# Kernel tuning notes

Hardware: AMD Instinct MI355X
Metric: run time of the kernel (lower is better)

Reference implementation:

```python
"""Bidirectional hybrid encoder trunk: interleaved differential-attention / short-gated-conv layers, each followed by a gated ConvFFN.
Inputs: x (BATCH, SEQ, D_MODEL) float32, positions (BATCH, SEQ) int32, stacked per-layer parameters.
Output: (BATCH, SEQ, D_MODEL) after a final RMSNorm.
"""
import math
import jax, jax.numpy as jnp
from jax import lax


D_MODEL = 1024
BATCH = 32
SEQ = 2048
DEPTH = 2

N_MIXERS = 2
N_HEADS = 8
HEAD_DIM = 64
V_DIM = 2 * HEAD_DIM
Q_BLOCK = 128
ROPE_THETA = 10000.0
CONV_WIDTH = 3
D_FF = 2816
RMS_EPS = 1e-5
N_ATTN_LAYERS = (DEPTH + N_MIXERS - 1) // N_MIXERS
N_CONV_LAYERS = (DEPTH + N_MIXERS - 2) // N_MIXERS


def rms_norm(x, g):
    xf = x.astype(jnp.float32)
    y = xf * lax.rsqrt(jnp.mean(xf * xf, axis=-1, keepdims=True) + RMS_EPS)
    return (y * g.astype(jnp.float32)).astype(x.dtype)


def dwconv3(x, w):
    xp = jnp.pad(x, ((0, 0), (1, 1), (0, 0)))
    return xp[:, :-2] * w[0] + xp[:, 1:-1] * w[1] + xp[:, 2:] * w[2]


def rotary_cos_sin(positions, dim):
    inv_freq = ROPE_THETA ** (-jnp.arange(0, dim, 2, dtype=jnp.float32) / dim)
    ang = positions.astype(jnp.float32)[..., None] * inv_freq
    return jnp.cos(ang), jnp.sin(ang)


def apply_rotary(x, cos, sin):
    x1, x2 = jnp.split(x.astype(jnp.float32), 2, axis=-1)
    c = cos[:, :, None, :]
    s = sin[:, :, None, :]
    return jnp.concatenate([x1 * c - x2 * s, x2 * c + x1 * s], axis=-1).astype(x.dtype)


def diff_attention(h, positions, w_qkv, lq1, lk1, lq2, lk2, subln_g, w_o, lambda_init):
    B, S, _ = h.shape
    q, k, v = jnp.split(h @ w_qkv, 3, axis=-1)
    q = q.reshape(B, S, 2 * N_HEADS, HEAD_DIM)
    k = k.reshape(B, S, 2 * N_HEADS, HEAD_DIM)
    v = v.reshape(B, S, N_HEADS, V_DIM)
    cos, sin = rotary_cos_sin(positions, HEAD_DIM)
    q = apply_rotary(q, cos, sin) * (HEAD_DIM ** -0.5)
    k = apply_rotary(k, cos, sin)
    q = q.reshape(B, S, N_HEADS, 2, HEAD_DIM)
    k = k.reshape(B, S, N_HEADS, 2, HEAD_DIM)
    lq1f, lk1f = lq1.astype(jnp.float32), lk1.astype(jnp.float32)
    lq2f, lk2f = lq2.astype(jnp.float32), lk2.astype(jnp.float32)
    lam = jnp.exp(jnp.sum(lq1f * lk1f)) - jnp.exp(jnp.sum(lq2f * lk2f)) + lambda_init
    nb = S // Q_BLOCK
    qb = q.reshape(B, nb, Q_BLOCK, N_HEADS, 2, HEAD_DIM).transpose(1, 0, 2, 3, 4, 5)

    def attend(q_blk):
        s = jnp.einsum('bqhcd,bkhcd->bhcqk', q_blk, k, preferred_element_type=jnp.float32)
        p = jax.nn.softmax(s, axis=-1)
        a = p[:, :, 0] - lam * p[:, :, 1]
        return jnp.einsum('bhqk,bkhe->bqhe', a.astype(v.dtype), v)

    o = lax.map(attend, qb)
    o = o.transpose(1, 0, 2, 3, 4).reshape(B, S, N_HEADS, V_DIM)
    o = rms_norm(o, subln_g) * (1.0 - lambda_init)
    return o.reshape(B, S, N_HEADS * V_DIM) @ w_o


def short_conv_mixer(h, w_in, conv_w, w_out):
    b, c, u = jnp.split(h @ w_in, 3, axis=-1)
    return (b * dwconv3(c * u, conv_w)) @ w_out


def conv_ffn(h, w_up, conv_w, conv_b, w_down):
    u = dwconv3(h @ w_up, conv_w) + conv_b
    gate, val = jnp.split(u, 2, axis=-1)
    return (jax.nn.silu(gate) * val) @ w_down


def setup_inputs(seed: int = 0) -> dict:
    key = jax.random.key(seed)
    ks = jax.random.split(key, 24)

    def nrm(k, shape, scale):
        return jax.random.normal(k, shape, dtype=jnp.float32) * scale

    NA, NC, L = N_ATTN_LAYERS, N_CONV_LAYERS, DEPTH
    x = nrm(ks[0], (BATCH, SEQ, D_MODEL), 1.0)
    positions = jnp.broadcast_to(jnp.arange(SEQ, dtype=jnp.int32), (BATCH, SEQ))
    return {
        'x': x,
        'positions': positions,
        'attn_norm_g': 1.0 + nrm(ks[1], (NA, D_MODEL), 0.02),
        'attn_w_qkv': nrm(ks[2], (NA, D_MODEL, 3 * D_MODEL), D_MODEL ** -0.5),
        'attn_lambda_q1': nrm(ks[3], (NA, HEAD_DIM), 0.1),
        'attn_lambda_k1': nrm(ks[4], (NA, HEAD_DIM), 0.1),
        'attn_lambda_q2': nrm(ks[5], (NA, HEAD_DIM), 0.1),
        'attn_lambda_k2': nrm(ks[6], (NA, HEAD_DIM), 0.1),
        'attn_subln_g': 1.0 + nrm(ks[7], (NA, V_DIM), 0.02),
        'attn_w_o': nrm(ks[8], (NA, D_MODEL, D_MODEL), D_MODEL ** -0.5),
        'conv_norm_g': 1.0 + nrm(ks[9], (NC, D_MODEL), 0.02),
        'conv_w_in': nrm(ks[10], (NC, D_MODEL, 3 * D_MODEL), D_MODEL ** -0.5),
        'conv_w': nrm(ks[11], (NC, CONV_WIDTH, D_MODEL), CONV_WIDTH ** -0.5),
        'conv_w_out': nrm(ks[12], (NC, D_MODEL, D_MODEL), D_MODEL ** -0.5),
        'ffn_norm_g': 1.0 + nrm(ks[13], (L, D_MODEL), 0.02),
        'ffn_w_up': nrm(ks[14], (L, D_MODEL, 2 * D_FF), D_MODEL ** -0.5),
        'ffn_conv_w': nrm(ks[15], (L, CONV_WIDTH, 2 * D_FF), CONV_WIDTH ** -0.5),
        'ffn_conv_b': nrm(ks[16], (L, 2 * D_FF), 0.02),
        'ffn_w_down': nrm(ks[17], (L, D_FF, D_MODEL), D_FF ** -0.5),
        'final_norm_g': 1.0 + nrm(ks[18], (D_MODEL,), 0.02),
    }


def reference(x, positions, attn_norm_g, attn_w_qkv, attn_lambda_q1, attn_lambda_k1, attn_lambda_q2, attn_lambda_k2, attn_subln_g, attn_w_o, conv_norm_g, conv_w_in, conv_w, conv_w_out, ffn_norm_g, ffn_w_up, ffn_conv_w, ffn_conv_b, ffn_w_down, final_norm_g):
    for i in range(DEPTH):
        if i % N_MIXERS == 0:
            a = i // N_MIXERS
            lambda_init = 0.8 - 0.6 * math.exp(-0.3 * i)
            h = rms_norm(x, attn_norm_g[a])
            x = x + diff_attention(h, positions, attn_w_qkv[a], attn_lambda_q1[a], attn_lambda_k1[a],
                                   attn_lambda_q2[a], attn_lambda_k2[a], attn_subln_g[a], attn_w_o[a],
                                   lambda_init)
        else:
            c = i // N_MIXERS
            h = rms_norm(x, conv_norm_g[c])
            x = x + short_conv_mixer(h, conv_w_in[c], conv_w[c], conv_w_out[c])
        h = rms_norm(x, ffn_norm_g[i])
        x = x + conv_ffn(h, ffn_w_up[i], ffn_conv_w[i], ffn_conv_b[i], ffn_w_down[i])
    return rms_norm(x, final_norm_g)
```

## Files before the change

kernel.hip:

```cpp
#include <hip/hip_runtime.h>
#include <hip/hip_cooperative_groups.h>
#include <cstdio>
#include <cstdint>
namespace pg8 {
#define PG8_LAS __attribute__((address_space(3)))
typedef unsigned short bf16_t;
typedef short bf16x8 __attribute__((ext_vector_type(8)));
typedef float f32x4 __attribute__((ext_vector_type(4)));
typedef unsigned u32x4 __attribute__((ext_vector_type(4)));
constexpr int BM = 256, BK = 64, HALF = 128, HTB = HALF * BK * 2  , STAGE_BYTES = 8 * HTB, NXCD = 8, WGM = 8;

__host__ __device__ __forceinline__ int lds_byte(int r, int c) { const int st = (r >> 4) * 2 + (c >> 5), rr = r & 15, cc = c & 31, ob = rr * 64 + cc * 2; return st * 1024 + (ob ^ (((ob >> 9) & 1) << 5)); }
__host__ __device__ __forceinline__ void stage_rc(int b, int& R, int& C) { const int st = b / 1024, sb = b % 1024, swz = sb ^ (((sb >> 9) & 1) << 5); R = (st >> 1) * 16 + swz / 64; C = (st & 1) * 32 + (swz % 64) / 2; }
__host__ __device__ __forceinline__ int perm32(int rho) { const int n = rho >> 4, i = rho & 15; return 8 * (i >> 2) + 4 * n + (i & 3); }

struct Unit { int pm, pn; };
struct Gemm { const bf16_t* A; const bf16_t* Bt; int M, N, K; };

struct StaticOrder {
    int nM, nN, nwg, G, c;
    __host__ __device__ void init(int M, int N, int G_, int c_) { nM = M / BM; nN = N / BM; nwg = nM * nN; G = G_; c = c_; }
    __host__ __device__ bool next(int i, Unit& u) const {
        const long L = (long)i * G + c; if (L >= nwg) return false;
        int wgid = (int)L; { const int q = nwg / NXCD, r = nwg % NXCD, xcd = wgid % NXCD, off = wgid / NXCD; wgid = (xcd < r ? xcd * (q + 1) : r * (q + 1) + (xcd - r) * q) + off; }
        const int nig = WGM * nN, gid = wgid / nig, fm = gid * WGM, gsz = (nM - fm) < WGM ? (nM - fm) : WGM;
        u.pm = fm + ((wgid % nig) % gsz); u.pn = (wgid % nig) / gsz; return true;
    }
    __device__ __forceinline__ void a_ready(const Unit&) const {}
    __device__ __forceinline__ void done(const Unit&) const {}
};

__device__ __forceinline__ unsigned cvt_pk_bf16(float lo, float hi) { unsigned r; asm volatile("v_cvt_pk_bf16_f32 %0, %1, %2" : "=v"(r) : "v"(lo), "v"(hi)); return r; }
typedef float f32x2 __attribute__((ext_vector_type(2)));

__device__ __forceinline__ float row_rstd(const float* ssq, int row) {
    const f32x4* p = (const f32x4*)(ssq + (size_t)row * 16);
    const f32x4 a = p[0], b = p[1], c = p[2], d = p[3];
    const float s = (((a[0] + a[1]) + (a[2] + a[3])) + ((b[0] + b[1]) + (b[2] + b[3]))) + (((c[0] + c[1]) + (c[2] + c[3])) + ((d[0] + d[1]) + (d[2] + d[3])));
    return __builtin_amdgcn_rsqf(s * (1.0f / 1024.0f) + 1e-5f);
}
__device__ __forceinline__ void rows_rstd(const float* ssq, int row0, int fq, float (&rs)[2][4]) {
    f32x4 p[2][4];
#pragma unroll
    for (int ai = 0; ai < 2; ++ai)
#pragma unroll
        for (int m = 0; m < 4; ++m) p[ai][m] = *(const f32x4*)(ssq + (size_t)(row0 + ai * HALF + m * 16) * 16 + 4 * fq);
#pragma unroll
    for (int ai = 0; ai < 2; ++ai)
#pragma unroll
        for (int m = 0; m < 4; ++m) { float s = (p[ai][m][0] + p[ai][m][1]) + (p[ai][m][2] + p[ai][m][3]); s += __shfl_xor(s, 16); s += __shfl_xor(s, 32);
            rs[ai][m] = __builtin_amdgcn_rsqf(s * (1.0f / 1024.0f) + 1e-5f); }
}
struct EpiRope {
    static constexpr bool PERM = true, AFTER_DRAIN = false;
    bf16_t* Q; bf16_t* K; bf16_t* V; const float* ssq; const float* tcos; const float* tsin; float qscale;
    __device__ __forceinline__ void operator()(const f32x4 (&acc)[2][2][4][2], const Unit& u, int wr, int wc, int fr, int fq) const {
        const int t = u.pn >> 2;
        const int colt = (u.pn & 3) * BM + wc * 32 + 8 * fq;
        const int row0 = u.pm * BM + wr * 64 + fr;
        const int fi = 4 * ((wc & 1) * 4 + fq);
        float rs[2][4]; rows_rstd(ssq, row0, fq, rs);
        if (t < 2) {
            bf16_t* base = (t == 0) ? Q : K; const float sc = (t == 0) ? qscale : 1.f;
#pragma unroll
            for (int ai = 0; ai < 2; ++ai) {
                f32x4 c4[4], s4[4];
#pragma unroll
                for (int m = 0; m < 4; ++m) { const int row = row0 + ai * HALF + m * 16; c4[m] = *(const f32x4*)(tcos + (size_t)row * 32 + fi); s4[m] = *(const f32x4*)(tsin + (size_t)row * 32 + fi); }
#pragma unroll
                for (int m = 0; m < 4; ++m) {
                    const int row = row0 + ai * HALF + m * 16;
                    const float k = rs[ai][m] * sc;
                    bf16_t* rowp = base + (size_t)row * 1024 + colt;
#pragma unroll
                    for (int bj = 0; bj < 2; ++bj) {
                        const f32x4 x1 = acc[ai][bj][m][0] * k, x2 = acc[ai][bj][m][1] * k;
                        const f32x4 y1 = x1 * c4[m] - x2 * s4[m], y2 = x2 * c4[m] + x1 * s4[m];
                        u32x4 w; w.x = cvt_pk_bf16(y1[0], y1[1]); w.y = cvt_pk_bf16(y1[2], y1[3]); w.z = cvt_pk_bf16(y2[0], y2[1]); w.w = cvt_pk_bf16(y2[2], y2[3]);
                        *(u32x4*)(rowp + bj * HALF) = w;
                    }
                }
            }
        } else {
#pragma unroll
            for (int ai = 0; ai < 2; ++ai)
#pragma unroll
                for (int m = 0; m < 4; ++m) {
                    const int row = row0 + ai * HALF + m * 16;
                    const float k = rs[ai][m];
                    bf16_t* rowp = V + (size_t)row * 1024 + colt;
#pragma unroll
                    for (int bj = 0; bj < 2; ++bj) {
                        const f32x4 v0 = acc[ai][bj][m][0] * k, v1 = acc[ai][bj][m][1] * k;
                        u32x4 w; w.x = cvt_pk_bf16(v0[0], v0[1]); w.y = cvt_pk_bf16(v0[2], v0[3]); w.z = cvt_pk_bf16(v1[0], v1[1]); w.w = cvt_pk_bf16(v1[2], v1[3]);
                        *(u32x4*)(rowp + bj * HALF) = w;
                    }
                }
        }
    }
};
struct EpiScale {
    static constexpr bool PERM = true, AFTER_DRAIN = false;
    bf16_t* O; int ldc; const float* ssq; int row_off;
    __device__ __forceinline__ void operator()(const f32x4 (&acc)[2][2][4][2], const Unit& u, int wr, int wc, int fr, int fq) const {
        const int row0 = u.pm * BM + wr * 64 + fr, col0 = u.pn * BM + wc * 32 + 8 * fq;
        float rs[2][4]; rows_rstd(ssq, row_off + row0, fq, rs);
#pragma unroll
        for (int ai = 0; ai < 2; ++ai)
#pragma unroll
            for (int m = 0; m < 4; ++m) {
                const int row = row0 + ai * HALF + m * 16;
                const float k = rs[ai][m];
                bf16_t* rowp = O + (size_t)row * ldc + col0;
#pragma unroll
                for (int bj = 0; bj < 2; ++bj) {
                    const f32x4 v0 = acc[ai][bj][m][0] * k, v1 = acc[ai][bj][m][1] * k;
                    u32x4 w; w.x = cvt_pk_bf16(v0[0], v0[1]); w.y = cvt_pk_bf16(v0[2], v0[3]); w.z = cvt_pk_bf16(v1[0], v1[1]); w.w = cvt_pk_bf16(v1[2], v1[3]);
                    *(u32x4*)(rowp + bj * HALF) = w;
                }
            }
    }
};
template <bool BASE_F32> struct EpiRes {
    static constexpr bool PERM = true, AFTER_DRAIN = false;
    const float* basef; bf16_t* xb; float* ssq_out;
    __device__ __forceinline__ void operator()(const f32x4 (&acc)[2][2][4][2], const Unit& u, int wr, int wc, int fr, int fq) const {
        const int row0 = u.pm * BM + wr * 64 + fr, col0 = u.pn * BM + wc * 32 + 8 * fq;
#pragma unroll
        for (int ai = 0; ai < 2; ++ai) {
            f32x4 bf[BASE_F32 ? 4 : 1][2][2]; u32x4 bb[BASE_F32 ? 1 : 4][2];
#pragma unroll
            for (int m = 0; m < 4; ++m) { const size_t off = (size_t)(row0 + ai * HALF + m * 16) * 1024 + col0;
#pragma unroll
                for (int bj = 0; bj < 2; ++bj) {
                    if constexpr (BASE_F32) { bf[m][bj][0] = *(const f32x4*)(basef + off + bj * HALF); bf[m][bj][1] = *(const f32x4*)(basef + off + bj * HALF + 4); }
                    else bb[m][bj] = *(const u32x4*)(xb + off + bj * HALF); } }
#pragma unroll
            for (int m = 0; m < 4; ++m) {
                const int row = row0 + ai * HALF + m * 16; const size_t off = (size_t)row * 1024 + col0; float ss = 0.f;
#pragma unroll
                for (int bj = 0; bj < 2; ++bj) {
                    f32x4 b0, b1;
                    if constexpr (BASE_F32) { b0 = bf[m][bj][0]; b1 = bf[m][bj][1]; }
                    else { const u32x4 w = bb[m][bj];
                        b0 = (f32x4){__builtin_bit_cast(float, w.x << 16), __builtin_bit_cast(float, w.x & 0xffff0000u), __builtin_bit_cast(float, w.y << 16), __builtin_bit_cast(float, w.y & 0xffff0000u)};
                        b1 = (f32x4){__builtin_bit_cast(float, w.z << 16), __builtin_bit_cast(float, w.z & 0xffff0000u), __builtin_bit_cast(float, w.w << 16), __builtin_bit_cast(float, w.w & 0xffff0000u)}; }
                    const f32x4 o0 = b0 + acc[ai][bj][m][0], o1 = b1 + acc[ai][bj][m][1];
                    ss += ((o0[0] * o0[0] + o0[1] * o0[1]) + (o0[2] * o0[2] + o0[3] * o0[3])) + ((o1[0] * o1[0] + o1[1] * o1[1]) + (o1[2] * o1[2] + o1[3] * o1[3]));
                    u32x4 w; w.x = cvt_pk_bf16(o0[0], o0[1]); w.y = cvt_pk_bf16(o0[2], o0[3]); w.z = cvt_pk_bf16(o1[0], o1[1]); w.w = cvt_pk_bf16(o1[2], o1[3]);
                    *(u32x4*)(xb + off + bj * HALF) = w;
                }
                ss += __shfl_xor(ss, 16); ss += __shfl_xor(ss, 32);
                if (fq == 0) ssq_out[(size_t)row * 16 + u.pn * 4 + wc] = ss;
            }
        }
    }
};
struct EpiNull {
    static constexpr bool PERM = true, AFTER_DRAIN = false;
    float* sink;
    __device__ __forceinline__ void operator()(const f32x4 (&acc)[2][2][4][2], const Unit& u, int wr, int wc, int fr, int fq) const {
        float s = 0.f;
#pragma unroll
        for (int ai = 0; ai < 2; ++ai)
#pragma unroll
            for (int bj = 0; bj < 2; ++bj)
#pragma unroll
                for (int m = 0; m < 4; ++m)
#pragma unroll
                    for (int n = 0; n < 2; ++n) s += (acc[ai][bj][m][n][0] + acc[ai][bj][m][n][1]) + (acc[ai][bj][m][n][2] + acc[ai][bj][m][n][3]);
        if (s == 1.2345678e30f) sink[0] = s;
    }
};
template <class Epi, class Sched, bool ALIGN_EPI = false, bool SP2 = false>
__device__ __forceinline__ void gemm_phase(PG8_LAS unsigned char* lds, const Gemm g, const Sched& S, const Epi& E) {
    int tid = threadIdx.x; asm volatile("" : "+v"(tid));
    const int wid = __builtin_amdgcn_readfirstlane(tid >> 6), lane = tid & 63, wr = wid >> 2, wc = wid & 3, fr = lane & 15, fq = lane >> 4;
    const int K = g.K, nt = K / BK;
    unsigned voffA[2], voffB[2];
#pragma unroll
    for (int i = 0; i < 2; ++i) { int R, C; stage_rc(tid * 16 + i * 8192, R, C); const int Rb = Epi::PERM ? ((R & ~31) + perm32(R & 31)) : R;
        voffA[i] = (unsigned)(R * K + C) * 2u; voffB[i] = (unsigned)(Rb * K + C) * 2u; }
    const size_t kstep = (size_t)(BK * 2);
    const size_t hstep = (size_t)HALF * K * 2;
    const size_t tstep = 2 * hstep;
    const unsigned ldsw = (unsigned)wid * 1024u;
    const int aoff = lds_byte(wr * 64 + fr, fq * 8), boff = lds_byte(wc * 32 + fr, fq * 8);
#define PG8_SA(b, h) (((b) * 2 + (h)) * HTB)
#define PG8_SB(b, h) ((4 + (b) * 2 + (h)) * HTB)
#define PG8_STAGE(bufoff, gbase, voff) do { _Pragma("unroll") for (int _i = 0; _i < 2; ++_i) \
        __builtin_amdgcn_global_load_lds((const unsigned*)((const char*)(gbase) + (voff)[_i]), (PG8_LAS unsigned*)(lds + (bufoff) + ldsw + _i * 8192), 16, 0, 0); } while (0)
#define PG8_LDA(dst, b, h) do { _Pragma("unroll") for (int m = 0; m < 4; ++m) _Pragma("unroll") for (int k = 0; k < 2; ++k) dst[m][k] = *(const PG8_LAS bf16x8*)(lds + PG8_SA(b, h) + aoff + m * 2048 + k * 1024); } while (0)
#define PG8_LDB(dst, b, h) do { _Pragma("unroll") for (int n = 0; n < 2; ++n) _Pragma("unroll") for (int k = 0; k < 2; ++k) dst[n][k] = *(const PG8_LAS bf16x8*)(lds + PG8_SB(b, h) + boff + n * 2048 + k * 1024); } while (0)
#define PG8_MMA(ai, bj, At, Bt) do { __builtin_amdgcn_s_setprio(1); _Pragma("unroll") for (int m = 0; m < 4; ++m) _Pragma("unroll") for (int n = 0; n < 2; ++n) _Pragma("unroll") for (int k = 0; k < 2; ++k) \
        acc[ai][bj][m][n] = __builtin_amdgcn_mfma_f32_16x16x32_bf16(Bt[n][k], At[m][k], acc[ai][bj][m][n], 0, 0, 0); __builtin_amdgcn_s_setprio(0); } while (0)
#define PG8_WAIT_V(n) asm volatile("s_waitcnt vmcnt(" #n ")" ::: "memory")
#define PG8_WAIT_L(n) asm volatile("s_waitcnt lgkmcnt(" #n ")" ::: "memory")
#define PG8_BAR __builtin_amdgcn_s_barrier()
#define PG8_SCHED __builtin_amdgcn_sched_barrier(0)
    Unit cur, nxt; int ui = 0;
    if (!S.next(0, cur)) return;
    f32x4 acc[2][2][4][2];
#pragma unroll
    for (int a = 0; a < 2; ++a)
#pragma unroll
        for (int b = 0; b < 2; ++b)
#pragma unroll
            for (int m = 0; m < 4; ++m)
#pragma unroll
                for (int n = 0; n < 2; ++n) acc[a][b][m][n] = (f32x4){0.f, 0.f, 0.f, 0.f};
    bf16x8 At[4][2], B0[2][2], B1[2][2];
    const char* cA = (const char*)g.A + (size_t)cur.pm * tstep; const char* cB = (const char*)g.Bt + (size_t)cur.pn * tstep;
    S.a_ready(cur);
    if constexpr (SP2) {
        PG8_STAGE(PG8_SB(0, 0), cB, voffB); PG8_STAGE(PG8_SB(0, 1), cB + hstep, voffB); PG8_STAGE(PG8_SA(0, 0), cA, voffA); PG8_STAGE(PG8_SA(0, 1), cA + hstep, voffA);
        if (wr == 1) PG8_BAR;
        PG8_WAIT_V(2); PG8_BAR;
        PG8_STAGE(PG8_SB(1, 0), cB + kstep, voffB); PG8_STAGE(PG8_SA(1, 0), cA + kstep, voffA); PG8_STAGE(PG8_SB(1, 1), cB + hstep + kstep, voffB);
        PG8_WAIT_V(6); PG8_BAR;
    } else {
        PG8_STAGE(PG8_SB(0, 0), cB, voffB); PG8_STAGE(PG8_SA(0, 0), cA, voffA); PG8_STAGE(PG8_SB(0, 1), cB + hstep, voffB); PG8_STAGE(PG8_SA(0, 1), cA + hstep, voffA);
        if (wr == 1) PG8_BAR;
        PG8_WAIT_V(4); PG8_BAR;
        PG8_STAGE(PG8_SB(1, 0), cB + kstep, voffB); PG8_STAGE(PG8_SA(1, 0), cA + kstep, voffA); PG8_STAGE(PG8_SB(1, 1), cB + hstep + kstep, voffB);
        PG8_WAIT_V(6); PG8_BAR;
    }
    for (;;) {
        const bool has_next = S.next(ui + 1, nxt);
        const char* nA = has_next ? (const char*)g.A + (size_t)nxt.pm * tstep : cA; const char* nB = has_next ? (const char*)g.Bt + (size_t)nxt.pn * tstep : cB;
        for (int t = 0; t < nt; t += 2) {
            const bool last = (t == nt - 2);
            const char* a1 = cA + (size_t)(t + 1) * kstep;
            const char* a2 = last ? nA : cA + (size_t)(t + 2) * kstep; const char* b2 = last ? nB : cB + (size_t)(t + 2) * kstep;
            const char* a3 = a2 + kstep; const char* b3 = b2 + kstep;
            if (last && has_next) S.a_ready(nxt);
            if constexpr (SP2) {
            PG8_LDB(B0, 0, 0); PG8_LDB(B1, 0, 1); PG8_SCHED; PG8_LDA(At, 0, 0); PG8_STAGE(PG8_SA(1, 1), a1 + hstep, voffA);
            PG8_WAIT_V(8); PG8_WAIT_L(0); PG8_BAR; PG8_MMA(0, 0, At, B0); PG8_MMA(0, 1, At, B1); PG8_BAR; PG8_SCHED;
            PG8_LDA(At, 0, 1); PG8_STAGE(PG8_SB(0, 0), b2, voffB); PG8_STAGE(PG8_SB(0, 1), b2 + hstep, voffB); PG8_STAGE(PG8_SA(0, 0), a2, voffA);
            PG8_WAIT_V(8); PG8_WAIT_L(0); PG8_BAR; PG8_MMA(1, 0, At, B0); PG8_MMA(1, 1, At, B1); PG8_BAR; PG8_SCHED;
            PG8_LDB(B0, 1, 0); PG8_LDB(B1, 1, 1); PG8_SCHED; PG8_LDA(At, 1, 0); PG8_STAGE(PG8_SA(0, 1), a2 + hstep, voffA);
            PG8_WAIT_V(8); PG8_WAIT_L(0); PG8_BAR; PG8_MMA(0, 0, At, B0); PG8_MMA(0, 1, At, B1); PG8_BAR; PG8_SCHED;
            PG8_LDA(At, 1, 1); PG8_STAGE(PG8_SB(1, 0), b3, voffB); PG8_STAGE(PG8_SB(1, 1), b3 + hstep, voffB); PG8_STAGE(PG8_SA(1, 0), a3, voffA);
            PG8_WAIT_V(8); PG8_WAIT_L(0); PG8_BAR; PG8_MMA(1, 0, At, B0); PG8_MMA(1, 1, At, B1); PG8_BAR; PG8_SCHED;
            } else {
            PG8_LDB(B0, 0, 0); PG8_SCHED; PG8_LDA(At, 0, 0); PG8_STAGE(PG8_SA(1, 1), a1 + hstep, voffA);
            PG8_WAIT_L(8); PG8_BAR; PG8_WAIT_L(0); PG8_MMA(0, 0, At, B0); PG8_BAR; PG8_SCHED;
            PG8_LDB(B1, 0, 1); PG8_STAGE(PG8_SB(0, 0), b2, voffB);
            PG8_BAR; PG8_WAIT_L(0); PG8_MMA(0, 1, At, B1); PG8_BAR;
            PG8_LDA(At, 0, 1); PG8_STAGE(PG8_SA(0, 0), a2, voffA);
            PG8_BAR; PG8_WAIT_L(0); PG8_MMA(1, 0, At, B0); PG8_BAR; PG8_SCHED;
            PG8_STAGE(PG8_SB(0, 1), b2 + hstep, voffB);
            PG8_WAIT_V(6); PG8_BAR; PG8_MMA(1, 1, At, B1); PG8_BAR;
            PG8_LDB(B0, 1, 0); PG8_SCHED; PG8_LDA(At, 1, 0); PG8_STAGE(PG8_SA(0, 1), a2 + hstep, voffA);
            PG8_WAIT_L(8); PG8_BAR; PG8_WAIT_L(0); PG8_MMA(0, 0, At, B0); PG8_BAR; PG8_SCHED;
            PG8_LDB(B1, 1, 1); PG8_STAGE(PG8_SB(1, 0), b3, voffB);
            PG8_BAR; PG8_WAIT_L(0); PG8_MMA(0, 1, At, B1); PG8_BAR;
            PG8_LDA(At, 1, 1); PG8_STAGE(PG8_SA(1, 0), a3, voffA);
            PG8_BAR; PG8_WAIT_L(0); PG8_MMA(1, 0, At, B0); PG8_BAR; PG8_SCHED;
            PG8_STAGE(PG8_SB(1, 1), b3 + hstep, voffB);
            PG8_WAIT_V(6); PG8_BAR; PG8_MMA(1, 1, At, B1); PG8_BAR;
            }
        }
        if constexpr (ALIGN_EPI) { if (wr == 0) PG8_BAR; }
        if constexpr (!Epi::AFTER_DRAIN) { E(acc, cur, wr, wc, fr, fq); S.done(cur); }
        if (!has_next) break;
#pragma unroll
        for (int a = 0; a < 2; ++a)
#pragma unroll
            for (int b = 0; b < 2; ++b)
#pragma unroll
                for (int m = 0; m < 4; ++m)
#pragma unroll
                    for (int n = 0; n < 2; ++n) acc[a][b][m][n] = (f32x4){0.f, 0.f, 0.f, 0.f};
        cur = nxt; cA = nA; cB = nB; ++ui;
        if constexpr (ALIGN_EPI) { if (wr == 1) PG8_BAR; }
    }
    PG8_WAIT_V(0);
    if constexpr (!ALIGN_EPI) { if (wr == 0) PG8_BAR; }
    PG8_BAR;
    if constexpr (Epi::AFTER_DRAIN) { E.fused(acc, cur, wr, wc, fr, fq, lds, wid, lane); S.done(cur); }
#undef PG8_SA
#undef PG8_SB
#undef PG8_STAGE
#undef PG8_LDA
#undef PG8_LDB
#undef PG8_MMA
#undef PG8_WAIT_V
#undef PG8_WAIT_L
#undef PG8_BAR
#undef PG8_SCHED
}
}

namespace att {
typedef unsigned short bf16_t;
using bf16x8 = __attribute__((ext_vector_type(8))) short;
using s16x4  = __attribute__((ext_vector_type(4))) short;
using f32x16 = __attribute__((ext_vector_type(16))) float;
using u32x4  = __attribute__((ext_vector_type(4))) unsigned;
using f32x4a = __attribute__((ext_vector_type(4))) float;
constexpr int DV = 128, DQK = 64, NW = 8, QBLK = 32, KVBLK = 64, LD = 1024, SEQ = 2048;
constexpr int SHM_V = KVBLK * DV * 2, SHM_K = KVBLK * DQK * 2, OFF_V = 0, OFF_K = 2 * SHM_V, OFF_WS = OFF_K + 2 * SHM_K, SHM_TOTAL = OFF_WS + NW * 64 * 4;
constexpr float THR2 = 11.5f;
#define AKSW(row, colB) ((row) * 128 + ((colB) ^ ((((row) >> 1) & 7) << 4)))
#define ASBAR() __builtin_amdgcn_sched_barrier(0)
__device__ __forceinline__ int crow(int r, int hi) { return (r & 3) + 8 * (r >> 2) + 4 * hi; }
__device__ __forceinline__ unsigned cvtpk(float lo, float hi) { unsigned r; asm volatile("v_cvt_pk_bf16_f32 %0, %1, %2" : "=v"(r) : "v"(lo), "v"(hi)); return r; }

__device__ __forceinline__ void partialSM(f32x16& p0, f32x16& p1, float& m_reg, float& mn, float& alpha) {
  float pmax = p0[0];
#pragma unroll
  for (int r = 1; r < 16; ++r) pmax = fmaxf(pmax, p0[r]);
#pragma unroll
  for (int r = 0; r < 16; ++r) pmax = fmaxf(pmax, p1[r]);
  { auto rr = __builtin_amdgcn_permlane32_swap(__float_as_uint(pmax), __float_as_uint(pmax), false, false);
    pmax = fmaxf(__uint_as_float(rr[0]), __uint_as_float(rr[1])); }
  if (__builtin_expect(__all(pmax - m_reg <= THR2), 1)) { mn = m_reg; alpha = 1.f; }
  else { mn = fmaxf(m_reg, pmax); alpha = __builtin_amdgcn_exp2f(m_reg - mn); m_reg = mn; }
#pragma unroll
  for (int r = 0; r < 16; ++r) p0[r] = p0[r] - mn;
#pragma unroll
  for (int r = 0; r < 16; ++r) p1[r] = p1[r] - mn;
#pragma unroll
  for (int r = 0; r < 16; ++r) p0[r] = __builtin_amdgcn_exp2f(p0[r]);
}
__device__ __forceinline__ void finishSM(f32x16& p0, f32x16& p1, float alpha, float& l_reg, bf16x8& pa0, bf16x8& pa1, bf16x8& pa2, bf16x8& pa3) {
#pragma unroll
  for (int r = 0; r < 16; ++r) p1[r] = __builtin_amdgcn_exp2f(p1[r]);
  float ps = 0;
#pragma unroll
  for (int r = 0; r < 16; ++r) ps += p0[r];
#pragma unroll
  for (int r = 0; r < 16; ++r) ps += p1[r];
  { auto rr = __builtin_amdgcn_permlane32_swap(__float_as_uint(ps), __float_as_uint(ps), false, false);
    ps = __uint_as_float(rr[0]) + __uint_as_float(rr[1]); }
  l_reg = l_reg * alpha + ps;
#define APK4(P, BASE, OUT) do { unsigned a0 = cvtpk(P[BASE + 0], P[BASE + 1]), a1 = cvtpk(P[BASE + 2], P[BASE + 3]);   \
    unsigned b0 = cvtpk(P[BASE + 4], P[BASE + 5]), b1 = cvtpk(P[BASE + 6], P[BASE + 7]);                              \
    auto r0 = __builtin_amdgcn_permlane32_swap(a0, b0, false, false); auto r1 = __builtin_amdgcn_permlane32_swap(a1, b1, false, false); \
    u32x4 w = {r0[0], r1[0], r0[1], r1[1]}; OUT = *reinterpret_cast<bf16x8*>(&w); } while (0)
  APK4(p0, 0, pa0); APK4(p0, 8, pa1); APK4(p1, 0, pa2); APK4(p1, 8, pa3);
#undef APK4
}
__device__ __forceinline__ void qkt(f32x16& p0, f32x16& p1, const char* Ks, const bf16x8* qr, int r32, int hi) {
  p0 = f32x16{}; p1 = f32x16{};
#pragma unroll
  for (int d0 = 0; d0 < 4; ++d0) { const int cb = d0 * 32 + hi * 16;
    const bf16x8 b0 = *reinterpret_cast<const bf16x8*>(Ks + AKSW(r32, cb));
    const bf16x8 b1 = *reinterpret_cast<const bf16x8*>(Ks + AKSW(32 + r32, cb));
    p0 = __builtin_amdgcn_mfma_f32_32x32x16_bf16(b0, qr[d0], p0, 0, 0, 0);
    p1 = __builtin_amdgcn_mfma_f32_32x32x16_bf16(b1, qr[d0], p1, 0, 0, 0); }
}
__device__ __forceinline__ int v_st(int k, int c) { const int kk = (k & ~0xC) | ((k & 4) << 1) | ((k & 8) >> 1); return ((kk >> 3) * 4 + (c >> 5)) * 512 + ((kk & 7) * 32 + (c & 31)) * 2; }
__device__ __forceinline__ int v_rd_base(int lane) { return ((lane & 3) << 3) | (((lane >> 2) & 3) << 6) | (((lane >> 4) & 1) << 5) | (((lane >> 5) & 1) << 8); }
constexpr int v_rd_off(int d0, int ks, int half) { return d0 * 512 + ks * 4096 + half * 2048; }
template <int OFF> __device__ __forceinline__ s16x4 tr_read(int vb) {
  s16x4 r; asm volatile("ds_read_b64_tr_b16 %0, %1 offset:%2" : "=&v"(r) : "v"(vb), "i"(OFF) : "memory"); return r;
}
template <int D0> __device__ __forceinline__ void pv_one(f32x16& od, int vb, bf16x8 pa0, bf16x8 pa1, bf16x8 pa2, bf16x8 pa3) {
  const s16x4 l0 = tr_read<v_rd_off(D0, 0, 0)>(vb), h0 = tr_read<v_rd_off(D0, 0, 1)>(vb), l1 = tr_read<v_rd_off(D0, 1, 0)>(vb), h1 = tr_read<v_rd_off(D0, 1, 1)>(vb);
  const s16x4 l2 = tr_read<v_rd_off(D0, 2, 0)>(vb), h2 = tr_read<v_rd_off(D0, 2, 1)>(vb), l3 = tr_read<v_rd_off(D0, 3, 0)>(vb), h3 = tr_read<v_rd_off(D0, 3, 1)>(vb);
  asm volatile("s_waitcnt lgkmcnt(0)" ::: "memory"); ASBAR();
#define APK(L, H) (bf16x8){L[0], L[1], L[2], L[3], H[0], H[1], H[2], H[3]}
  od = __builtin_amdgcn_mfma_f32_32x32x16_bf16(pa0, APK(l0, h0), od, 0, 0, 0);
  od = __builtin_amdgcn_mfma_f32_32x32x16_bf16(pa1, APK(l1, h1), od, 0, 0, 0);
  od = __builtin_amdgcn_mfma_f32_32x32x16_bf16(pa2, APK(l2, h2), od, 0, 0, 0);
  od = __builtin_amdgcn_mfma_f32_32x32x16_bf16(pa3, APK(l3, h3), od, 0, 0, 0);
#undef APK
}
__device__ __forceinline__ void pv_d0(f32x16* o, int vb, bf16x8 pa0, bf16x8 pa1, bf16x8 pa2, bf16x8 pa3) {
  pv_one<0>(o[0], vb, pa0, pa1, pa2, pa3); pv_one<1>(o[1], vb, pa0, pa1, pa2, pa3); pv_one<2>(o[2], vb, pa0, pa1, pa2, pa3); pv_one<3>(o[3], vb, pa0, pa1, pa2, pa3);
}

__device__ __forceinline__ void attn_pass(const bf16_t* __restrict__ Qb, const bf16_t* __restrict__ Kh, const bf16_t* __restrict__ Vh, char* lds, f32x16 (&o)[4]) {
  int tid = threadIdx.x; asm volatile("" : "+v"(tid));
  const int wid = tid >> 6, lane = tid & 63, r32 = lane & 31, hi = lane >> 5;
  char* V_lds = lds + OFF_V; char* K_lds = lds + OFF_K;
  float* ws = (float*)(lds + OFF_WS) + wid * 64; float* li_l = ws; float* al_l = ws + 32;
  float m_reg = -1e30f, l_reg = 0; bf16x8 qr[4];
#pragma unroll
  for (int d = 0; d < 4; ++d) o[d] = f32x16{};
  const bf16_t* Qw = Qb + (long)(wid * QBLK + r32) * LD + hi * 8;
#pragma unroll
  for (int d0 = 0; d0 < 4; ++d0) qr[d0] = *reinterpret_cast<const bf16x8*>(Qw + d0 * 16);
  const int sr = tid >> 4, sc = (tid & 15) * 8, vst0 = v_st(sr, sc), vst1 = v_st(32 + sr, sc);
  const int kr = tid >> 3, kc = (tid & 7) * 8, kst = AKSW(kr, kc * 2);
  const int vb0 = (int)(uintptr_t)V_lds + v_rd_base(lane);
  bf16x8 vsA0, vsA1, ksA, vsB0, vsB1, ksB;
#define ASLOAD(S, k0) do { vs##S##0 = *reinterpret_cast<const bf16x8*>(&Vh[(long)((k0) + sr) * LD + sc]); vs##S##1 = *reinterpret_cast<const bf16x8*>(&Vh[(long)((k0) + 32 + sr) * LD + sc]); \
    ks##S = *reinterpret_cast<const bf16x8*>(&Kh[(long)((k0) + kr) * LD + kc]); } while (0)
#define ASWRITE(b, S) do { *(bf16x8*)(V_lds + (b) * SHM_V + vst0) = vs##S##0; *(bf16x8*)(V_lds + (b) * SHM_V + vst1) = vs##S##1; *(bf16x8*)(K_lds + (b) * SHM_K + kst) = ks##S; } while (0)
#define ASWAIT() asm volatile("s_waitcnt vmcnt(3)" ::: "memory")
#define ARESC(a) do { if (__any((a) < 1.f)) { if (hi == 0) al_l[r32] = (a); asm volatile("s_waitcnt lgkmcnt(0)" ::: "memory"); \
    _Pragma("unroll") for (int d = 0; d < 4; ++d) _Pragma("unroll") for (int r = 0; r < 16; ++r) o[d][r] *= al_l[crow(r, hi)]; } } while (0)
  f32x16 pA0, pA1, pB0, pB1; float mnA, mnB, alA, alB; bf16x8 pa0, pa1, pa2, pa3; constexpr int NT = SEQ / KVBLK;
  ASLOAD(A, 0); asm volatile("s_waitcnt vmcnt(0)" ::: "memory"); ASWRITE(0, A); __syncthreads();
  qkt(pA0, pA1, K_lds, qr, r32, hi); partialSM(pA0, pA1, m_reg, mnA, alA);
  ASLOAD(B, KVBLK); ASLOAD(A, 2 * KVBLK);
  ASWAIT(); ASWRITE(1, B); __syncthreads();
  for (int j = 1; j + 1 < NT; j += 2) {
    ASBAR(); qkt(pB0, pB1, K_lds + SHM_K, qr, r32, hi);
    finishSM(pA0, pA1, alA, l_reg, pa0, pa1, pa2, pa3); ASBAR();
    ASLOAD(B, (j + 2) * KVBLK); ASBAR();
    pv_d0(o, vb0, pa0, pa1, pa2, pa3); partialSM(pB0, pB1, m_reg, mnB, alB);
    __syncthreads(); ASWAIT(); ASWRITE(0, A);
    ARESC(alB); __syncthreads();
    ASBAR(); qkt(pA0, pA1, K_lds, qr, r32, hi);
    finishSM(pB0, pB1, alB, l_reg, pa0, pa1, pa2, pa3); ASBAR();
    if (j + 3 < NT) ASLOAD(A, (j + 3) * KVBLK); ASBAR();
    pv_d0(o, vb0 + SHM_V, pa0, pa1, pa2, pa3); partialSM(pA0, pA1, m_reg, mnA, alA);
    __syncthreads(); ASWAIT(); ASWRITE(1, B);
    ARESC(alA); __syncthreads();
  }
  ASBAR(); qkt(pB0, pB1, K_lds + SHM_K, qr, r32, hi);
  finishSM(pA0, pA1, alA, l_reg, pa0, pa1, pa2, pa3); ASBAR();
  pv_d0(o, vb0, pa0, pa1, pa2, pa3); partialSM(pB0, pB1, m_reg, mnB, alB);
  __syncthreads(); ARESC(alB);
  finishSM(pB0, pB1, alB, l_reg, pa0, pa1, pa2, pa3); ASBAR();
  pv_d0(o, vb0 + SHM_V, pa0, pa1, pa2, pa3);
  if (hi == 0) li_l[r32] = l_reg; asm volatile("s_waitcnt lgkmcnt(0)" ::: "memory");
#pragma unroll
  for (int r = 0; r < 16; ++r) { const float rl = __builtin_amdgcn_rcpf(li_l[crow(r, hi)]);
#pragma unroll
    for (int d = 0; d < 4; ++d) o[d][r] *= rl; }
  __syncthreads();
#undef ASLOAD
#undef ASWRITE
#undef ASWAIT
#undef ARESC
}

__device__ __forceinline__ void attn_unit(int b, int h, int qb, const bf16_t* Q, const bf16_t* K, const bf16_t* V, bf16_t* O, float* stash,
                                          float lam, const float* subg, float osc, char* lds) {
  const long rowbase = (long)b * SEQ, q0 = (long)qb * 256;
  const bf16_t* Qb = Q + (rowbase + q0) * LD + h * 128; const bf16_t* Kh = K + rowbase * LD + h * 128; const bf16_t* Vh = V + rowbase * LD + h * 128;
#pragma unroll 1
  for (int c = 0; c < 2; ++c) {
    f32x16 o[4];
    attn_pass(Qb + c * 64, Kh + c * 64, Vh, lds, o);
    int zz = 0; asm volatile("" : "+v"(zz));
    const int tid = (int)threadIdx.x + zz, wid = tid >> 6, lane = tid & 63, r32 = lane & 31, hi = lane >> 5;
    f32x4a* st = (f32x4a*)(stash + ((size_t)blockIdx.x * 512 + tid) * 64);
    if (c == 0) {
#pragma unroll
      for (int d = 0; d < 4; ++d)
#pragma unroll
        for (int q = 0; q < 4; ++q) st[d * 4 + q] = (f32x4a){o[d][4 * q], o[d][4 * q + 1], o[d][4 * q + 2], o[d][4 * q + 3]};
    } else {
      float g4[4];
#pragma unroll
      for (int d = 0; d < 4; ++d) g4[d] = subg[32 * d + r32] * osc;
      bf16_t* Ow = O + (rowbase + q0 + wid * QBLK) * LD + h * 128 + r32;
#pragma unroll
      for (int q = 0; q < 4; ++q) {
        f32x4a s4[4];
#pragma unroll
        for (int d = 0; d < 4; ++d) s4[d] = st[d * 4 + q];
#pragma unroll
        for (int j = 0; j < 4; ++j) { const int r = 4 * q + j;
          float e[4];
#pragma unroll
          for (int d = 0; d < 4; ++d) e[d] = s4[d][j] - lam * o[d][r];
          float ss = (e[0] * e[0] + e[1] * e[1]) + (e[2] * e[2] + e[3] * e[3]);
          ss += __shfl_xor(ss, 1); ss += __shfl_xor(ss, 2); ss += __shfl_xor(ss, 4); ss += __shfl_xor(ss, 8); ss += __shfl_xor(ss, 16);
          const float rs = __builtin_amdgcn_rsqf(ss * (1.0f / 128.0f) + 1e-5f);
          const int orow = crow(r, hi);
#pragma unroll
          for (int d = 0; d < 4; ++d) Ow[(long)orow * LD + d * 32] = (bf16_t)(cvtpk(e[d] * rs * g4[d], 0.f) & 0xffffu);
        }
      }
    }
  }
}
#undef AKSW
#undef ASBAR
}

namespace cg = cooperative_groups;
#define LAS __attribute__((address_space(3)))
typedef unsigned short bf16;
typedef unsigned v4u __attribute__((ext_vector_type(4)));
typedef float f32x4 __attribute__((ext_vector_type(4)));
typedef short bf16x8 __attribute__((ext_vector_type(8)));
constexpr int NWAVES = 8, NTHR = 512;
constexpr int BATCH = 32, SEQ = 2048, D = 1024, M = BATCH * SEQ, FF = 2816, FF2 = 2 * FF, NH = 8;
constexpr int MH = M / 2;
constexpr size_t MiB = 1u << 20;
constexpr size_t WS_WQKV = 0, WS_WO = 6 * MiB, WS_WIN = 8 * MiB, WS_WOUT = 14 * MiB, WS_WUP0 = 16 * MiB, WS_WUP1 = 27 * MiB, WS_WDN0 = 38 * MiB, WS_WDN1 = 44 * MiB;
constexpr size_t WS_COS = 64 * MiB, WS_SIN = 72 * MiB;
constexpr size_t WS_SSQ = 80 * MiB, SSQ_BYTES = 4 * MiB;
constexpr size_t WS_XB = 104 * MiB;
constexpr size_t WS_R = 232 * MiB;
constexpr size_t WS_Q = WS_R, WS_K = WS_R + 128 * MiB, WS_V = WS_R + 256 * MiB, WS_O = WS_R + 384 * MiB;
constexpr size_t WS_G = WS_R, WS_U = WS_R + 352 * MiB;
constexpr size_t WS_STASH = 936 * MiB;
constexpr size_t WS_END = 1000 * MiB;
constexpr int LDS_BYTES = 147456;
static_assert(att::SHM_TOTAL <= 131072, "attention LDS");

__device__ __forceinline__ unsigned f2bf(float f) { unsigned u = __builtin_bit_cast(unsigned, f); return (u + 0x7fffu + ((u >> 16) & 1u)) >> 16; }
__device__ __forceinline__ unsigned pk2(float lo, float hi) { return f2bf(lo) | (f2bf(hi) << 16); }
__device__ __forceinline__ float bflo(unsigned w) { return __builtin_bit_cast(float, w << 16); }
__device__ __forceinline__ float bfhi(unsigned w) { return __builtin_bit_cast(float, w & 0xffff0000u); }
__device__ __forceinline__ float wave_sum(float v) {
#pragma unroll
    for (int o = 1; o < 64; o <<= 1) v += __shfl_xor(v, o);
    return v;
}
__device__ __forceinline__ int dest_row(int mode, int n) {
    if (mode == 1 && n < 2048) { const int d = n & 63, dd = d & 31; return (n & ~63) + 8 * (dd >> 2) + (dd & 3) + ((d >> 5) << 2); }
    return n;
}
__device__ __forceinline__ void transpose_item(const float* W, int K, int N, bf16* WT, const float* gk, int mode, LAS float* scr, int item, int lane) {
    const int nblk = N / 32, kb = item / nblk, nb = item % nblk, k0 = 64 * kb, n0 = 32 * nb;
#pragma unroll 8
    for (int i = 0; i < 32; ++i) { const int kk = 2 * i + (lane >> 5); const float g = gk ? gk[k0 + kk] : 1.f; scr[kk * 33 + (lane & 31)] = W[(size_t)(k0 + kk) * N + n0 + (lane & 31)] * g; }
    asm volatile("s_waitcnt lgkmcnt(0)" ::: "memory");
    const int c = lane & 7;
#pragma unroll
    for (int j = 0; j < 4; ++j) { const int n = (lane >> 3) + 8 * j; const LAS float* s = scr + (8 * c) * 33 + n;
        v4u o; o.x = pk2(s[0 * 33], s[1 * 33]); o.y = pk2(s[2 * 33], s[3 * 33]); o.z = pk2(s[4 * 33], s[5 * 33]); o.w = pk2(s[6 * 33], s[7 * 33]);
        *(v4u*)(WT + (size_t)dest_row(mode, n0 + n) * K + k0 + 8 * c) = o; }
    asm volatile("s_waitcnt lgkmcnt(0)" ::: "memory");
}
__device__ __forceinline__ void sincos_cw(float a, float& s, float& c) {
    const float kf = rintf(a * 0.63661977236758134f); const int k = (int)kf;
    float r = fmaf(kf, -1.5703125f, a); r = fmaf(kf, -4.837512969970703125e-4f, r); r = fmaf(kf, -7.54978995489188216e-8f, r);
    const float z = r * r;
    const float sp = fmaf(r * z, fmaf(z, fmaf(z, -1.9515295891e-4f, 8.3321608736e-3f), -1.6666654611e-1f), r);
    const float cp = fmaf(z * z, fmaf(z, fmaf(z, 2.443315711809948e-5f, -1.388731625493765e-3f), 4.166664568298827e-2f), fmaf(z, -0.5f, 1.0f));
    const float ss = (k & 1) ? cp : sp, cc = (k & 1) ? sp : cp;
    s = (k & 2) ? -ss : ss; c = ((k + 1) & 2) ? -cc : cc;
}

struct Args {
    const float* x; const int* pos;
    const float *attn_g, *w_qkv, *lq1, *lk1, *lq2, *lk2, *subg, *w_o, *conv_g, *w_in, *conv_w, *w_out, *ffn_g, *w_up, *ffn_cw, *ffn_cb, *w_dn, *fin_g;
    float* out; unsigned char* ws;
};

__device__ __forceinline__ void ffn_ew_phase(const bf16* U, bf16* G, const float* cw, const float* cb, int gtid, int nthreads) {
    constexpr int TC = 32, NFC = FF / 8, NITEM = (MH / TC) * NFC;
    for (int it = gtid; it < NITEM; it += nthreads) {
        const int fc = it % NFC, tc = it / NFC, t0 = tc * TC, f0 = fc * 8;
        float wg[3][8], wv[3][8], bg[8], bv[8];
#pragma unroll
        for (int j = 0; j < 3; ++j)
#pragma unroll
            for (int h = 0; h < 2; ++h) { const f32x4 a = *(const f32x4*)(cw + (size_t)j * FF2 + f0 + 4 * h), b = *(const f32x4*)(cw + (size_t)j * FF2 + FF + f0 + 4 * h);
#pragma unroll
                for (int e = 0; e < 4; ++e) { wg[j][4 * h + e] = a[e]; wv[j][4 * h + e] = b[e]; } }
#pragma unroll
        for (int h = 0; h < 2; ++h) { const f32x4 a = *(const f32x4*)(cb + f0 + 4 * h), b = *(const f32x4*)(cb + FF + f0 + 4 * h);
#pragma unroll
            for (int e = 0; e < 4; ++e) { bg[4 * h + e] = a[e]; bv[4 * h + e] = b[e]; } }
        const bf16* up = U + (size_t)t0 * FF2 + f0;
        const v4u zero = {0u, 0u, 0u, 0u};
        v4u pg, pv, cg_, cv, ng, nv;
        if (t0 % SEQ == 0) { pg = zero; pv = zero; } else { pg = *(const v4u*)(up - FF2); pv = *(const v4u*)(up - FF2 + FF); }
        cg_ = *(const v4u*)(up); cv = *(const v4u*)(up + FF);
#pragma unroll 4
        for (int i = 0; i < TC; ++i) {
            if (i == TC - 1 && (t0 + TC) % SEQ == 0) { ng = zero; nv = zero; } else { ng = *(const v4u*)(up + (size_t)(i + 1) * FF2); nv = *(const v4u*)(up + (size_t)(i + 1) * FF2 + FF); }
            v4u o;
#pragma unroll
            for (int q = 0; q < 4; ++q) {
                const float g0 = fmaf(wg[0][2 * q], bflo(pg[q]), fmaf(wg[1][2 * q], bflo(cg_[q]), fmaf(wg[2][2 * q], bflo(ng[q]), bg[2 * q])));
                const float g1 = fmaf(wg[0][2 * q + 1], bfhi(pg[q]), fmaf(wg[1][2 * q + 1], bfhi(cg_[q]), fmaf(wg[2][2 * q + 1], bfhi(ng[q]), bg[2 * q + 1])));
                const float v0 = fmaf(wv[0][2 * q], bflo(pv[q]), fmaf(wv[1][2 * q], bflo(cv[q]), fmaf(wv[2][2 * q], bflo(nv[q]), bv[2 * q])));
                const float v1 = fmaf(wv[0][2 * q + 1], bfhi(pv[q]), fmaf(wv[1][2 * q + 1], bfhi(cv[q]), fmaf(wv[2][2 * q + 1], bfhi(nv[q]), bv[2 * q + 1])));
                const float s0 = g0 * __builtin_amdgcn_rcpf(1.f + __builtin_amdgcn_exp2f(-1.4426950408889634f * g0));
                const float s1 = g1 * __builtin_amdgcn_rcpf(1.f + __builtin_amdgcn_exp2f(-1.4426950408889634f * g1));
                o[q] = pk2(s0 * v0, s1 * v1);
            }
            *(v4u*)(G + (size_t)(t0 + i) * FF + f0) = o;
            pg = cg_; pv = cv; cg_ = ng; cv = nv;
        }
    }
}
__device__ __forceinline__ void mixer_ew_phase(const bf16* R, bf16* Y, const float* cw, int gtid, int nthreads) {
    constexpr int TC = 32, NFC = D / 8, NITEM = (M / TC) * NFC;
    for (int it = gtid; it < NITEM; it += nthreads) {
        const int fc = it % NFC, tc = it / NFC, t0 = tc * TC, f0 = fc * 8;
        float w[3][8];
#pragma unroll
        for (int j = 0; j < 3; ++j)
#pragma unroll
            for (int h = 0; h < 2; ++h) { const f32x4 a = *(const f32x4*)(cw + (size_t)j * D + f0 + 4 * h);
#pragma unroll
                for (int e = 0; e < 4; ++e) w[j][4 * h + e] = a[e]; }
        const bf16* rp = R + (size_t)t0 * (3 * D) + f0;
        float p[8], c[8], n[8];
#define MIX_CU(dst, ptr) do { const v4u c_ = *(const v4u*)((ptr) + D), u_ = *(const v4u*)((ptr) + 2 * D); \
        _Pragma("unroll") for (int q = 0; q < 4; ++q) { dst[2 * q] = bflo(c_[q]) * bflo(u_[q]); dst[2 * q + 1] = bfhi(c_[q]) * bfhi(u_[q]); } } while (0)
        if (t0 % SEQ == 0) {
#pragma unroll
            for (int e = 0; e < 8; ++e) p[e] = 0.f;
        } else MIX_CU(p, rp - 3 * D);
        MIX_CU(c, rp);
#pragma unroll 4
        for (int i = 0; i < TC; ++i) {
            if (i == TC - 1 && (t0 + TC) % SEQ == 0) {
#pragma unroll
                for (int e = 0; e < 8; ++e) n[e] = 0.f;
            } else MIX_CU(n, rp + (size_t)(i + 1) * (3 * D));
            const v4u b_ = *(const v4u*)(rp + (size_t)i * (3 * D));
            v4u o;
#pragma unroll
            for (int q = 0; q < 4; ++q) {
                const float y0 = bflo(b_[q]) * fmaf(w[0][2 * q], p[2 * q], fmaf(w[1][2 * q], c[2 * q], w[2][2 * q] * n[2 * q]));
                const float y1 = bfhi(b_[q]) * fmaf(w[0][2 * q + 1], p[2 * q + 1], fmaf(w[1][2 * q + 1], c[2 * q + 1], w[2][2 * q + 1] * n[2 * q + 1]));
                o[q] = pk2(y0, y1);
            }
            *(v4u*)(Y + (size_t)(t0 + i) * D + f0) = o;
#pragma unroll
            for (int e = 0; e < 8; ++e) { p[e] = c[e]; c[e] = n[e]; }
        }
#undef MIX_CU
    }
}

#ifndef PROBE_ATTN
#define PROBE_ATTN 1
#endif
#ifndef PROBE_EW
#define PROBE_EW 1
#endif
#ifndef PROBE_QKV
#define PROBE_QKV 1
#endif
typedef const __attribute__((address_space(4))) Args* CArgs;
__device__ __forceinline__ CArgs get_args() { CArgs p = (CArgs)__builtin_amdgcn_kernarg_segment_ptr(); asm volatile("" : "+s"(p)); return p; }
#define WSP(off) (a->ws + (off))
#define WUP_T(l) ((bf16*)WSP(WS_WUP0 + (size_t)(l) * (WS_WUP1 - WS_WUP0)))
#define WDN_T(l) ((bf16*)WSP(WS_WDN0 + (size_t)(l) * (WS_WDN1 - WS_WDN0)))
#define SSQ(i) ((float*)WSP(WS_SSQ + (size_t)(i) * SSQ_BYTES))
#define GEO() int tid = threadIdx.x; asm volatile("" : "+v"(tid)); const int lane = tid & 63, wave = __builtin_amdgcn_readfirstlane(tid >> 6); const int G = gridDim.x, bx = blockIdx.x; \
    const int vcu = (G % 8 == 0) ? (bx % 8) * (G / 8) + bx / 8 : bx; const int gw = vcu * NWAVES + wave, NGW = G * NWAVES, gtid = bx * NTHR + tid, NT = G * NTHR; \
    (void)lane; (void)gw; (void)NGW; (void)gtid; (void)NT; (void)vcu

__global__ void __launch_bounds__(NTHR, 2) mega_fwd(Args a_unused) {
    extern __shared__ __attribute__((aligned(16))) unsigned char lds[];
    cg::grid_group grid = cg::this_grid();
    LAS unsigned char* ldsl = (LAS unsigned char*)lds;

    {
        CArgs a = get_args(); GEO();
        bf16* Wqkv_t = (bf16*)WSP(WS_WQKV); bf16* Wo_t = (bf16*)WSP(WS_WO); bf16* Win_t = (bf16*)WSP(WS_WIN); bf16* Wout_t = (bf16*)WSP(WS_WOUT);
        float* tcos = (float*)WSP(WS_COS); float* tsin = (float*)WSP(WS_SIN); bf16* XB = (bf16*)WSP(WS_XB);
        LAS float* scr = (LAS float*)(ldsl + wave * 16384);
        constexpr int I_QKV = (D / 64) * (3 * D / 32), I_O = (D / 64) * (D / 32), I_UP = (D / 64) * (FF2 / 32), I_DN = (FF / 64) * (D / 32);
        constexpr int NITEMS = 2 * I_QKV + 2 * I_O + 2 * I_UP + 2 * I_DN;
        for (int it = gw; it < NITEMS; it += NGW) {
            int r = it;
            if (r < I_QKV) { transpose_item(a->w_qkv, D, 3 * D, Wqkv_t, a->attn_g, 1, scr, r, lane); continue; } r -= I_QKV;
            if (r < I_QKV) { transpose_item(a->w_in, D, 3 * D, Win_t, a->conv_g, 0, scr, r, lane); continue; } r -= I_QKV;
            if (r < I_O) { transpose_item(a->w_o, D, D, Wo_t, nullptr, 0, scr, r, lane); continue; } r -= I_O;
            if (r < I_O) { transpose_item(a->w_out, D, D, Wout_t, nullptr, 0, scr, r, lane); continue; } r -= I_O;
            if (r < I_UP) { transpose_item(a->w_up, D, FF2, WUP_T(0), a->ffn_g, 0, scr, r, lane); continue; } r -= I_UP;
            if (r < I_UP) { transpose_item(a->w_up + (size_t)D * FF2, D, FF2, WUP_T(1), a->ffn_g + D, 0, scr, r, lane); continue; } r -= I_UP;
            if (r < I_DN) { transpose_item(a->w_dn, FF, D, WDN_T(0), nullptr, 0, scr, r, lane); continue; } r -= I_DN;
            transpose_item(a->w_dn + (size_t)FF * D, FF, D, WDN_T(1), nullptr, 0, scr, r, lane);
        }
        const int* pos = a->pos;
        for (int i = gtid; i < M * 32; i += NT) {
            const int d = i & 31; const float inv = __builtin_amdgcn_exp2f(-(float)d * (13.287712379549449f / 32.0f));
            float s, c; sincos_cw((float)pos[i >> 5] * inv, s, c); tcos[i] = c; tsin[i] = s;
        }
        const float* x = a->x; float* ssq0 = SSQ(0);
        for (int m = gw; m < M; m += NGW) {
            const f32x4* xr = (const f32x4*)(x + (size_t)m * D) + lane; float s = 0.f;
            unsigned long long* o8 = (unsigned long long*)(XB + (size_t)m * D) + lane;
#pragma unroll
            for (int j = 0; j < 4; ++j) { const f32x4 v = xr[64 * j]; s += (v.x * v.x + v.y * v.y) + (v.z * v.z + v.w * v.w);
                o8[64 * j] = (unsigned long long)pk2(v.x, v.y) | ((unsigned long long)pk2(v.z, v.w) << 32); }
            s = wave_sum(s);
            if (lane < 16) ssq0[(size_t)m * 16 + lane] = lane == 0 ? s : 0.f;
        }
    }
    grid.sync();

    {
        CArgs a = get_args();
        pg8::Gemm g{(bf16*)WSP(WS_XB), (bf16*)WSP(WS_WQKV), M, 3 * D, D}; pg8::StaticOrder S; S.init(M, 3 * D, gridDim.x, blockIdx.x);
        pg8::EpiRope E{(bf16*)WSP(WS_Q), (bf16*)WSP(WS_K), (bf16*)WSP(WS_V), SSQ(0), (float*)WSP(WS_COS), (float*)WSP(WS_SIN), 0.125f * 1.4426950408889634f};
        for (int rep = 0; rep < PROBE_QKV; ++rep) pg8::gemm_phase<pg8::EpiRope, pg8::StaticOrder, true, true>(ldsl, g, S, E);
#ifdef PROBE_KLOOP
        { pg8::EpiNull EN{(float*)WSP(WS_STASH)}; pg8::gemm_phase<pg8::EpiNull, pg8::StaticOrder, true, true>(ldsl, g, S, EN); }
#endif
    }
    grid.sync();
    {
        CArgs a = get_args(); GEO();
        const float lambda_init = 0.8f - 0.6f * 1.0f;
        const float s1 = wave_sum(a->lq1[lane] * a->lk1[lane]), s2 = wave_sum(a->lq2[lane] * a->lk2[lane]);
        const float lam = __expf(s1) - __expf(s2) + lambda_init;
        const bf16* Qb = (const bf16*)WSP(WS_Q); const bf16* Kb = (const bf16*)WSP(WS_K); const bf16* Vb = (const bf16*)WSP(WS_V); bf16* Ob = (bf16*)WSP(WS_O);
        float* stash = (float*)WSP(WS_STASH); const float* subg = a->subg;
#pragma unroll 1
        for (int rep = 0; rep < PROBE_ATTN; ++rep)
#pragma unroll 1
        for (int i = 0;; ++i) {
            const int id = i * G + vcu; if (id >= BATCH * NH * (SEQ / 256)) break;
            const int bh = id >> 3, qb = id & 7;
            att::attn_unit(bh >> 3, bh & 7, qb, Qb, Kb, Vb, Ob, stash, lam, subg, 1.0f - lambda_init, (char*)lds);
        }
    }
    grid.sync();
    {
        CArgs a = get_args();
        pg8::Gemm g{(bf16*)WSP(WS_O), (bf16*)WSP(WS_WO), M, D, D}; pg8::StaticOrder S; S.init(M, D, gridDim.x, blockIdx.x);
        pg8::EpiRes<true> E{a->x, (bf16*)WSP(WS_XB), SSQ(1)};
        pg8::gemm_phase<pg8::EpiRes<true>, pg8::StaticOrder, true, true>(ldsl, g, S, E);
    }
    grid.sync();
#pragma unroll 1
    for (int layer = 0; layer < 2; ++layer) {
        if (layer == 1) {
            {   CArgs a = get_args();
                pg8::Gemm g{(bf16*)WSP(WS_XB), (bf16*)WSP(WS_WIN), M, 3 * D, D}; pg8::StaticOrder S; S.init(M, 3 * D, gridDim.x, blockIdx.x);
                pg8::EpiScale E{(bf16*)WSP(WS_Q), 3 * D, SSQ(2), 0};
                pg8::gemm_phase<pg8::EpiScale, pg8::StaticOrder, true, true>(ldsl, g, S, E); }
            grid.sync();
            {   CArgs a = get_args(); GEO();
                mixer_ew_phase((const bf16*)WSP(WS_Q), (bf16*)WSP(WS_O), a->conv_w, gtid, NT); }
            grid.sync();
            {   CArgs a = get_args();
                pg8::Gemm g{(bf16*)WSP(WS_O), (bf16*)WSP(WS_WOUT), M, D, D}; pg8::StaticOrder S; S.init(M, D, gridDim.x, blockIdx.x);
                pg8::EpiRes<false> E{nullptr, (bf16*)WSP(WS_XB), SSQ(3)};
                pg8::gemm_phase<pg8::EpiRes<false>, pg8::StaticOrder, true, true>(ldsl, g, S, E); }
            grid.sync();
        }
#pragma unroll 1
        for (int hf = 0; hf < 2; ++hf) {
            {   CArgs a = get_args();
                pg8::Gemm g{(bf16*)WSP(WS_XB) + (size_t)hf * MH * D, WUP_T(layer), MH, FF2, D}; pg8::StaticOrder S; S.init(MH, FF2, gridDim.x, blockIdx.x);
                pg8::EpiScale E{(bf16*)WSP(WS_U), FF2, SSQ(layer == 0 ? 1 : 3), hf * MH};
                pg8::gemm_phase<pg8::EpiScale, pg8::StaticOrder, true, true>(ldsl, g, S, E); }
            grid.sync();
            {   CArgs a = get_args(); GEO();
                for (int rep = 0; rep < PROBE_EW; ++rep) ffn_ew_phase((const bf16*)WSP(WS_U), (bf16*)WSP(WS_G) + (size_t)hf * MH * FF, a->ffn_cw + (size_t)layer * 3 * FF2, a->ffn_cb + (size_t)layer * FF2, gtid, NT); }
            grid.sync();
        }
        {   CArgs a = get_args();
            pg8::Gemm g{(bf16*)WSP(WS_G), WDN_T(layer), M, D, FF}; pg8::StaticOrder S; S.init(M, D, gridDim.x, blockIdx.x);
            pg8::EpiRes<false> E{nullptr, (bf16*)WSP(WS_XB), SSQ(layer == 0 ? 2 : 4)};
            pg8::gemm_phase<pg8::EpiRes<false>, pg8::StaticOrder, true, true>(ldsl, g, S, E); }
        grid.sync();
    }
    {   CArgs a = get_args(); GEO();
        float* out = a->out; const float* fg = a->fin_g; const float* ssq4 = SSQ(4); const bf16* XB = (const bf16*)WSP(WS_XB);
        for (int m = gw; m < M; m += NGW) {
            const float rs = pg8::row_rstd(ssq4, m);
            const v4u* xr = (const v4u*)(XB + (size_t)m * D) + lane; f32x4* orow = (f32x4*)(out + (size_t)m * D) + 2 * lane; const f32x4* gr = (const f32x4*)fg + 2 * lane;
#pragma unroll
            for (int j = 0; j < 2; ++j) { const v4u w = xr[64 * j]; const f32x4 g0 = gr[128 * j], g1 = gr[128 * j + 1];
                orow[128 * j] = (f32x4){bflo(w.x), bfhi(w.x), bflo(w.y), bfhi(w.y)} * rs * g0; orow[128 * j + 1] = (f32x4){bflo(w.z), bfhi(w.z), bflo(w.w), bfhi(w.w)} * rs * g1; }
        }
    }
}

extern "C" void kernel_launch(void* const* d_in, const int* in_sizes, int n_in, void* d_out, int out_size, void* d_ws, size_t ws_size, hipStream_t stream) {
    static int grid = 0;
    if (grid == 0) {
        if (n_in != 20 || in_sizes[0] != M * D || out_size != M * D || ws_size < WS_END) { fprintf(stderr, "kernel_launch: shape mismatch n_in %d in0 %d out %d ws %zu\n", n_in, n_in > 0 ? in_sizes[0] : -1, out_size, ws_size); grid = -1; return; }
        int dev = 0, cus = 0, per_cu = 0;
        if (hipGetDevice(&dev) != hipSuccess || hipDeviceGetAttribute(&cus, hipDeviceAttributeMultiprocessorCount, dev) != hipSuccess) { grid = -1; return; }
        if (hipFuncSetAttribute((const void*)mega_fwd, hipFuncAttributeMaxDynamicSharedMemorySize, LDS_BYTES) != hipSuccess) { fprintf(stderr, "kernel_launch: hipFuncSetAttribute failed\n"); grid = -1; return; }
        if (hipOccupancyMaxActiveBlocksPerMultiprocessor(&per_cu, (const void*)mega_fwd, NTHR, LDS_BYTES) != hipSuccess || per_cu < 1) { fprintf(stderr, "kernel_launch: occupancy query says %d\n", per_cu); per_cu = 1; }
        (void)hipGetLastError();
        grid = cus;
    }
    if (grid < 0) return;
    Args a{};
    a.x = (const float*)d_in[0]; a.pos = (const int*)d_in[1];
    a.attn_g = (const float*)d_in[2]; a.w_qkv = (const float*)d_in[3]; a.lq1 = (const float*)d_in[4]; a.lk1 = (const float*)d_in[5]; a.lq2 = (const float*)d_in[6]; a.lk2 = (const float*)d_in[7];
    a.subg = (const float*)d_in[8]; a.w_o = (const float*)d_in[9]; a.conv_g = (const float*)d_in[10]; a.w_in = (const float*)d_in[11]; a.conv_w = (const float*)d_in[12]; a.w_out = (const float*)d_in[13];
    a.ffn_g = (const float*)d_in[14]; a.w_up = (const float*)d_in[15]; a.ffn_cw = (const float*)d_in[16]; a.ffn_cb = (const float*)d_in[17]; a.w_dn = (const float*)d_in[18]; a.fin_g = (const float*)d_in[19];
    a.out = (float*)d_out; a.ws = (unsigned char*)d_ws;
    void* args[] = {&a};
    const hipError_t e = hipLaunchCooperativeKernel((const void*)mega_fwd, dim3(grid), dim3(NTHR), args, LDS_BYTES, stream);
    if (e != hipSuccess) fprintf(stderr, "kernel_launch: cooperative launch failed: %s (grid %d)\n", hipGetErrorString(e), grid);
}
```

Baseline: 5.713 ms.

## Fuse FFN depthwise conv and SiLU gating into up-projection GEMM epilogue

Fuses the FFN's 3-tap depthwise conv, bias, SiLU and gating into the up-projection GEMM epilogue. It permutes the up-weight columns so each tile holds matching gate and value columns, and shifts neighbour rows with DPP and LDS. Tile-boundary rows are saved to HU/HP scratch and patched before the down-projection GEMM. This removes the full U intermediate round trip, the separate elementwise phase, the half-batch split and two grid syncs. It also swaps shuffle reductions for ds_swizzle/bpermute and adds scheduling barriers, at the cost of more epilogue register pressure and tricky boundary logic.

```diff
diff --git a/kernel.hip b/kernel.hip
--- a/kernel.hip
+++ b/kernel.hip
@@ -2,6 +2,17 @@
 #include <hip/hip_cooperative_groups.h>
 #include <cstdio>
 #include <cstdint>
+
+template <int MASK> __device__ __forceinline__ float lane_xor_add(float x) {
+    if constexpr (MASK == 32) {
+        int l = (int)__builtin_amdgcn_mbcnt_hi(~0u, __builtin_amdgcn_mbcnt_lo(~0u, 0u)); asm volatile("" : "+v"(l));
+        return x + __builtin_bit_cast(float, __builtin_amdgcn_ds_bpermute((l ^ 32) << 2, __builtin_bit_cast(int, x))); }
+    else return x + __builtin_bit_cast(float, __builtin_amdgcn_ds_swizzle(__builtin_bit_cast(int, x), (MASK << 10) | 0x1F));
+}
+#ifndef DPP_PREV
+#define DPP_PREV 0x121
+#define DPP_NEXT 0x12F
+#endif
 namespace pg8 {
 #define PG8_LAS __attribute__((address_space(3)))
 typedef unsigned short bf16_t;
@@ -48,7 +59,7 @@
 #pragma unroll
     for (int ai = 0; ai < 2; ++ai)
 #pragma unroll
-        for (int m = 0; m < 4; ++m) { float s = (p[ai][m][0] + p[ai][m][1]) + (p[ai][m][2] + p[ai][m][3]); s += __shfl_xor(s, 16); s += __shfl_xor(s, 32);
+        for (int m = 0; m < 4; ++m) { float s = (p[ai][m][0] + p[ai][m][1]) + (p[ai][m][2] + p[ai][m][3]); s = lane_xor_add<16>(s); s = lane_xor_add<32>(s);
             rs[ai][m] = __builtin_amdgcn_rsqf(s * (1.0f / 1024.0f) + 1e-5f); }
 }
 struct EpiRope {
@@ -63,24 +74,27 @@
         if (t < 2) {
             bf16_t* base = (t == 0) ? Q : K; const float sc = (t == 0) ? qscale : 1.f;
 #pragma unroll
-            for (int ai = 0; ai < 2; ++ai) {
-                f32x4 c4[4], s4[4];
-#pragma unroll
-                for (int m = 0; m < 4; ++m) { const int row = row0 + ai * HALF + m * 16; c4[m] = *(const f32x4*)(tcos + (size_t)row * 32 + fi); s4[m] = *(const f32x4*)(tsin + (size_t)row * 32 + fi); }
-#pragma unroll
-                for (int m = 0; m < 4; ++m) {
-                    const int row = row0 + ai * HALF + m * 16;
-                    const float k = rs[ai][m] * sc;
-                    bf16_t* rowp = base + (size_t)row * 1024 + colt;
-#pragma unroll
-                    for (int bj = 0; bj < 2; ++bj) {
-                        const f32x4 x1 = acc[ai][bj][m][0] * k, x2 = acc[ai][bj][m][1] * k;
-                        const f32x4 y1 = x1 * c4[m] - x2 * s4[m], y2 = x2 * c4[m] + x1 * s4[m];
-                        u32x4 w; w.x = cvt_pk_bf16(y1[0], y1[1]); w.y = cvt_pk_bf16(y1[2], y1[3]); w.z = cvt_pk_bf16(y2[0], y2[1]); w.w = cvt_pk_bf16(y2[2], y2[3]);
-                        *(u32x4*)(rowp + bj * HALF) = w;
+            for (int ai = 0; ai < 2; ++ai)
+#pragma unroll
+                for (int mh = 0; mh < 2; ++mh) {
+                    f32x4 c4[2], s4[2];
+#pragma unroll
+                    for (int mm = 0; mm < 2; ++mm) { const int row = row0 + ai * HALF + (2 * mh + mm) * 16; c4[mm] = *(const f32x4*)(tcos + (size_t)row * 32 + fi); s4[mm] = *(const f32x4*)(tsin + (size_t)row * 32 + fi); }
+#pragma unroll
+                    for (int mm = 0; mm < 2; ++mm) {
+                        const int m = 2 * mh + mm, row = row0 + ai * HALF + m * 16;
+                        const float k = rs[ai][m] * sc;
+                        bf16_t* rowp = base + (size_t)row * 1024 + colt;
+#pragma unroll
+                        for (int bj = 0; bj < 2; ++bj) {
+                            const f32x4 x1 = acc[ai][bj][m][0] * k, x2 = acc[ai][bj][m][1] * k;
+                            const f32x4 y1 = x1 * c4[mm] - x2 * s4[mm], y2 = x2 * c4[mm] + x1 * s4[mm];
+                            u32x4 w; w.x = cvt_pk_bf16(y1[0], y1[1]); w.y = cvt_pk_bf16(y1[2], y1[3]); w.z = cvt_pk_bf16(y2[0], y2[1]); w.w = cvt_pk_bf16(y2[2], y2[3]);
+                            *(u32x4*)(rowp + bj * HALF) = w;
+                        }
                     }
+                    __builtin_amdgcn_sched_barrier(0);
                 }
-            }
         } else {
 #pragma unroll
             for (int ai = 0; ai < 2; ++ai)
@@ -150,8 +164,84 @@
                     u32x4 w; w.x = cvt_pk_bf16(o0[0], o0[1]); w.y = cvt_pk_bf16(o0[2], o0[3]); w.z = cvt_pk_bf16(o1[0], o1[1]); w.w = cvt_pk_bf16(o1[2], o1[3]);
                     *(u32x4*)(xb + off + bj * HALF) = w;
                 }
-                ss += __shfl_xor(ss, 16); ss += __shfl_xor(ss, 32);
+                ss = lane_xor_add<16>(ss); ss = lane_xor_add<32>(ss);
                 if (fq == 0) ssq_out[(size_t)row * 16 + u.pn * 4 + wc] = ss;
+            }
+        }
+    }
+};
+__device__ __forceinline__ float dpp_ror1_f(float x) { return __builtin_bit_cast(float, __builtin_amdgcn_update_dpp(0, __builtin_bit_cast(int, x), DPP_PREV, 0xF, 0xF, false)); }
+__device__ __forceinline__ float dpp_ror15_f(float x) { return __builtin_bit_cast(float, __builtin_amdgcn_update_dpp(0, __builtin_bit_cast(int, x), DPP_NEXT, 0xF, 0xF, false)); }
+__device__ __forceinline__ f32x4 dpp_ror1(f32x4 v) { f32x4 r; r.x = dpp_ror1_f(v.x); r.y = dpp_ror1_f(v.y); r.z = dpp_ror1_f(v.z); r.w = dpp_ror1_f(v.w); return r; }
+__device__ __forceinline__ f32x4 dpp_ror15(f32x4 v) { f32x4 r; r.x = dpp_ror15_f(v.x); r.y = dpp_ror15_f(v.y); r.z = dpp_ror15_f(v.z); r.w = dpp_ror15_f(v.w); return r; }
+__device__ __forceinline__ f32x4 sel4(bool c, f32x4 a, f32x4 b) { return (f32x4){c ? a[0] : b[0], c ? a[1] : b[1], c ? a[2] : b[2], c ? a[3] : b[3]}; }
+__device__ __forceinline__ float silu_f(float g) { return g * __builtin_amdgcn_rcpf(1.f + __builtin_amdgcn_exp2f(-1.4426950408889634f * g)); }
+struct EpiFfn {
+    static constexpr bool PERM = true, AFTER_DRAIN = false;
+    bf16_t* G; const float* ssq; const float* cw; const float* cb; float* HU; float* HP; PG8_LAS unsigned char* ex;
+    __device__ __forceinline__ void operator()(f32x4 (&acc)[2][2][4][2], const Unit& u, int wr, int wc, int fr_in, int fq_in) const {
+        typedef unsigned u32x2e __attribute__((ext_vector_type(2)));
+        int t_ = threadIdx.x; asm volatile("" : "+v"(t_)); const int fr = t_ & 15, fq = (t_ >> 4) & 3; (void)fr_in; (void)fq_in;
+        constexpr int FFc = 2816, FF2c = 5632;
+        const int row0 = u.pm * BM + wr * 64 + fr;
+        const bool is_first = (fr == 0), is_last = (fr == 15);
+#pragma unroll
+        for (int ai = 0; ai < 2; ++ai) {
+            f32x4 p[4];
+#pragma unroll
+            for (int m = 0; m < 4; ++m) p[m] = *(const f32x4*)(ssq + (size_t)(row0 + ai * HALF + m * 16) * 16 + 4 * fq);
+#pragma unroll
+            for (int m = 0; m < 4; ++m) { float s = (p[m][0] + p[m][1]) + (p[m][2] + p[m][3]); s = lane_xor_add<16>(s); s = lane_xor_add<32>(s);
+                const float r = __builtin_amdgcn_rsqf(s * (1.0f / 1024.0f) + 1e-5f);
+#pragma unroll
+                for (int bj = 0; bj < 2; ++bj)
+#pragma unroll
+                    for (int n = 0; n < 2; ++n) acc[ai][bj][m][n] = acc[ai][bj][m][n] * r; }
+        }
+        PG8_LAS float* EX = (PG8_LAS float*)ex;
+        const int cj = wc * 32 + 8 * fq;
+#pragma unroll
+        for (int ai = 0; ai < 2; ++ai)
+#pragma unroll
+            for (int bj = 0; bj < 2; ++bj)
+#pragma unroll
+                for (int n = 0; n < 2; ++n) {
+                    if (is_first) *(PG8_LAS f32x4*)(EX + ((ai * 2 + wr) * 2 + 0) * 256 + bj * 128 + cj + 4 * n) = acc[ai][bj][0][n];
+                    if (is_last)  *(PG8_LAS f32x4*)(EX + ((ai * 2 + wr) * 2 + 1) * 256 + bj * 128 + cj + 4 * n) = acc[ai][bj][3][n];
+                }
+        asm volatile("s_waitcnt lgkmcnt(0)" ::: "memory"); __builtin_amdgcn_s_barrier(); asm volatile("" ::: "memory");
+        const int f0 = u.pn * 128 + wc * 32 + 8 * fq;
+        const f32x4 zero4 = {0.f, 0.f, 0.f, 0.f};
+#pragma unroll
+        for (int ai = 0; ai < 2; ++ai) {
+            const int g = ai * 2 + wr;
+#pragma unroll
+            for (int bj = 0; bj < 2; ++bj) {
+#pragma unroll
+                for (int n = 0; n < 2; ++n) {
+                    f32x4 wgt[4];
+#pragma unroll
+                    for (int j = 0; j < 3; ++j) wgt[j] = *(const f32x4*)(cw + (size_t)j * FF2c + n * FFc + f0 + 4 * bj);
+                    wgt[3] = *(const f32x4*)(cb + n * FFc + f0 + 4 * bj);
+                    const f32x4 hp = (g == 0) ? zero4 : *(const PG8_LAS f32x4*)(EX + ((g - 1) * 2 + 1) * 256 + bj * 128 + cj + 4 * n);
+                    const f32x4 hn = (g == 3) ? zero4 : *(const PG8_LAS f32x4*)(EX + ((g + 1) * 2 + 0) * 256 + bj * 128 + cj + 4 * n);
+                    f32x4 r1p = hp, r15c = dpp_ror15(acc[ai][bj][0][n]);
+#pragma unroll
+                    for (int m = 0; m < 4; ++m) {
+                        const f32x4 X = acc[ai][bj][m][n];
+                        const f32x4 r1m = dpp_ror1(X);
+                        const f32x4 prev = sel4(is_first, r1p, r1m); r1p = r1m;
+                        const f32x4 r15n = (m < 3) ? dpp_ror15(acc[ai][bj][m < 3 ? m + 1 : 3][n]) : hn;
+                        const f32x4 next = sel4(is_last, r15n, r15c); r15c = r15n;
+                        const f32x4 Y = wgt[0] * prev + (wgt[1] * X + (wgt[2] * next + wgt[3]));
+                        if (m == 0) { if (g == 0 && is_first) { int co = cj; asm volatile("" : "+v"(co)); const size_t hb = ((size_t)u.pm * 2 + 0) * FF2c + u.pn * 256 + bj * 128 + co + 4 * n; *(f32x4*)(HU + hb) = X; *(f32x4*)(HP + hb) = Y; } }
+                        if (m == 3) { if (g == 3 && is_last) { int co = cj; asm volatile("" : "+v"(co)); const size_t hb = ((size_t)u.pm * 2 + 1) * FF2c + u.pn * 256 + bj * 128 + co + 4 * n; *(f32x4*)(HU + hb) = X; *(f32x4*)(HP + hb) = Y; } }
+                        if (n == 0) acc[ai][bj][m][0] = (f32x4){silu_f(Y[0]), silu_f(Y[1]), silu_f(Y[2]), silu_f(Y[3])};
+                        else { const f32x4 o = acc[ai][bj][m][0] * Y; u32x2e w; w.x = cvt_pk_bf16(o[0], o[1]); w.y = cvt_pk_bf16(o[2], o[3]);
+                            *(u32x2e*)(G + (size_t)(row0 + ai * HALF + m * 16) * FFc + f0 + 4 * bj) = w; }
+                    }
+                    __builtin_amdgcn_sched_barrier(0);
+                }
             }
         }
     }
@@ -314,7 +404,7 @@
   for (int r = 1; r < 16; ++r) pmax = fmaxf(pmax, p0[r]);
 #pragma unroll
   for (int r = 0; r < 16; ++r) pmax = fmaxf(pmax, p1[r]);
-  { auto rr = __builtin_amdgcn_permlane32_swap(__float_as_uint(pmax), __float_as_uint(pmax), false, false);
+  { unsigned xa = __float_as_uint(pmax), xb; asm volatile("v_mov_b32 %0, %1" : "=v"(xb) : "v"(xa)); auto rr = __builtin_amdgcn_permlane32_swap(xa, xb, false, false);
     pmax = fmaxf(__uint_as_float(rr[0]), __uint_as_float(rr[1])); }
   if (__builtin_expect(__all(pmax - m_reg <= THR2), 1)) { mn = m_reg; alpha = 1.f; }
   else { mn = fmaxf(m_reg, pmax); alpha = __builtin_amdgcn_exp2f(m_reg - mn); m_reg = mn; }
@@ -333,8 +423,7 @@
   for (int r = 0; r < 16; ++r) ps += p0[r];
 #pragma unroll
   for (int r = 0; r < 16; ++r) ps += p1[r];
-  { auto rr = __builtin_amdgcn_permlane32_swap(__float_as_uint(ps), __float_as_uint(ps), false, false);
-    ps = __uint_as_float(rr[0]) + __uint_as_float(rr[1]); }
+  ps = lane_xor_add<32>(ps);
   l_reg = l_reg * alpha + ps;
 #define APK4(P, BASE, OUT) do { unsigned a0 = cvtpk(P[BASE + 0], P[BASE + 1]), a1 = cvtpk(P[BASE + 2], P[BASE + 3]);   \
     unsigned b0 = cvtpk(P[BASE + 4], P[BASE + 5]), b1 = cvtpk(P[BASE + 6], P[BASE + 7]);                              \
@@ -463,7 +552,7 @@
 #pragma unroll
           for (int d = 0; d < 4; ++d) e[d] = s4[d][j] - lam * o[d][r];
           float ss = (e[0] * e[0] + e[1] * e[1]) + (e[2] * e[2] + e[3] * e[3]);
-          ss += __shfl_xor(ss, 1); ss += __shfl_xor(ss, 2); ss += __shfl_xor(ss, 4); ss += __shfl_xor(ss, 8); ss += __shfl_xor(ss, 16);
+          ss = lane_xor_add<1>(ss); ss = lane_xor_add<2>(ss); ss = lane_xor_add<4>(ss); ss = lane_xor_add<8>(ss); ss = lane_xor_add<16>(ss);
           const float rs = __builtin_amdgcn_rsqf(ss * (1.0f / 128.0f) + 1e-5f);
           const int orow = crow(r, hi);
 #pragma unroll
@@ -494,6 +583,7 @@
 constexpr size_t WS_R = 232 * MiB;
 constexpr size_t WS_Q = WS_R, WS_K = WS_R + 128 * MiB, WS_V = WS_R + 256 * MiB, WS_O = WS_R + 384 * MiB;
 constexpr size_t WS_G = WS_R, WS_U = WS_R + 352 * MiB;
+constexpr size_t WS_HU = WS_R + 352 * MiB, WS_HP = WS_HU + 16 * MiB;
 constexpr size_t WS_STASH = 936 * MiB;
 constexpr size_t WS_END = 1000 * MiB;
 constexpr int LDS_BYTES = 147456;
@@ -504,12 +594,12 @@
 __device__ __forceinline__ float bflo(unsigned w) { return __builtin_bit_cast(float, w << 16); }
 __device__ __forceinline__ float bfhi(unsigned w) { return __builtin_bit_cast(float, w & 0xffff0000u); }
 __device__ __forceinline__ float wave_sum(float v) {
-#pragma unroll
-    for (int o = 1; o < 64; o <<= 1) v += __shfl_xor(v, o);
+    v = lane_xor_add<1>(v); v = lane_xor_add<2>(v); v = lane_xor_add<4>(v); v = lane_xor_add<8>(v); v = lane_xor_add<16>(v); v = lane_xor_add<32>(v);
     return v;
 }
 __device__ __forceinline__ int dest_row(int mode, int n) {
     if (mode == 1 && n < 2048) { const int d = n & 63, dd = d & 31; return (n & ~63) + 8 * (dd >> 2) + (dd & 3) + ((d >> 5) << 2); }
+    if (mode == 2) { const int isval = n >= FF ? 1 : 0, ff = n - isval * FF, fl = ff & 127; return (ff >> 7) * 256 + 128 * ((fl >> 2) & 1) + 8 * (fl >> 3) + 4 * isval + (fl & 3); }
     return n;
 }
 __device__ __forceinline__ void transpose_item(const float* W, int K, int N, bf16* WT, const float* gk, int mode, LAS float* scr, int item, int lane) {
@@ -540,43 +630,18 @@
     float* out; unsigned char* ws;
 };
 
-__device__ __forceinline__ void ffn_ew_phase(const bf16* U, bf16* G, const float* cw, const float* cb, int gtid, int nthreads) {
-    constexpr int TC = 32, NFC = FF / 8, NITEM = (MH / TC) * NFC;
-    for (int it = gtid; it < NITEM; it += nthreads) {
-        const int fc = it % NFC, tc = it / NFC, t0 = tc * TC, f0 = fc * 8;
-        float wg[3][8], wv[3][8], bg[8], bv[8];
-#pragma unroll
-        for (int j = 0; j < 3; ++j)
-#pragma unroll
-            for (int h = 0; h < 2; ++h) { const f32x4 a = *(const f32x4*)(cw + (size_t)j * FF2 + f0 + 4 * h), b = *(const f32x4*)(cw + (size_t)j * FF2 + FF + f0 + 4 * h);
-#pragma unroll
-                for (int e = 0; e < 4; ++e) { wg[j][4 * h + e] = a[e]; wv[j][4 * h + e] = b[e]; } }
-#pragma unroll
-        for (int h = 0; h < 2; ++h) { const f32x4 a = *(const f32x4*)(cb + f0 + 4 * h), b = *(const f32x4*)(cb + FF + f0 + 4 * h);
-#pragma unroll
-            for (int e = 0; e < 4; ++e) { bg[4 * h + e] = a[e]; bv[4 * h + e] = b[e]; } }
-        const bf16* up = U + (size_t)t0 * FF2 + f0;
-        const v4u zero = {0u, 0u, 0u, 0u};
-        v4u pg, pv, cg_, cv, ng, nv;
-        if (t0 % SEQ == 0) { pg = zero; pv = zero; } else { pg = *(const v4u*)(up - FF2); pv = *(const v4u*)(up - FF2 + FF); }
-        cg_ = *(const v4u*)(up); cv = *(const v4u*)(up + FF);
-#pragma unroll 4
-        for (int i = 0; i < TC; ++i) {
-            if (i == TC - 1 && (t0 + TC) % SEQ == 0) { ng = zero; nv = zero; } else { ng = *(const v4u*)(up + (size_t)(i + 1) * FF2); nv = *(const v4u*)(up + (size_t)(i + 1) * FF2 + FF); }
-            v4u o;
-#pragma unroll
-            for (int q = 0; q < 4; ++q) {
-                const float g0 = fmaf(wg[0][2 * q], bflo(pg[q]), fmaf(wg[1][2 * q], bflo(cg_[q]), fmaf(wg[2][2 * q], bflo(ng[q]), bg[2 * q])));
-                const float g1 = fmaf(wg[0][2 * q + 1], bfhi(pg[q]), fmaf(wg[1][2 * q + 1], bfhi(cg_[q]), fmaf(wg[2][2 * q + 1], bfhi(ng[q]), bg[2 * q + 1])));
-                const float v0 = fmaf(wv[0][2 * q], bflo(pv[q]), fmaf(wv[1][2 * q], bflo(cv[q]), fmaf(wv[2][2 * q], bflo(nv[q]), bv[2 * q])));
-                const float v1 = fmaf(wv[0][2 * q + 1], bfhi(pv[q]), fmaf(wv[1][2 * q + 1], bfhi(cv[q]), fmaf(wv[2][2 * q + 1], bfhi(nv[q]), bv[2 * q + 1])));
-                const float s0 = g0 * __builtin_amdgcn_rcpf(1.f + __builtin_amdgcn_exp2f(-1.4426950408889634f * g0));
-                const float s1 = g1 * __builtin_amdgcn_rcpf(1.f + __builtin_amdgcn_exp2f(-1.4426950408889634f * g1));
-                o[q] = pk2(s0 * v0, s1 * v1);
-            }
-            *(v4u*)(G + (size_t)(t0 + i) * FF + f0) = o;
-            pg = cg_; pv = cv; cg_ = ng; cv = nv;
-        }
+__device__ __forceinline__ void ffn_fix_rows(int pm, bf16* Gm, const float* HU, const float* HP, const float* cw, int tid) {
+    for (int it = tid; it < 2 * 22 * 32; it += NTHR) {
+        const int q = it & 31, pn = (it >> 5) % 22, which = it / (32 * 22);
+        if (which == 0 ? ((pm & 7) == 0) : ((pm & 7) == 7)) continue;
+        const int j0 = 128 * (q & 1) + 8 * (q >> 1), f0 = 128 * pn + 4 * q, nb = which == 0 ? pm - 1 : pm + 1;
+        const size_t hb = ((size_t)pm * 2 + which) * FF2 + pn * 256 + j0, nbb = ((size_t)nb * 2 + (1 - which)) * FF2 + pn * 256 + j0;
+        const f32x4 pg = *(const f32x4*)(HP + hb), pv = *(const f32x4*)(HP + hb + 4), ug = *(const f32x4*)(HU + nbb), uv = *(const f32x4*)(HU + nbb + 4);
+        const int jw = which == 0 ? 0 : 2;
+        const f32x4 wg = *(const f32x4*)(cw + (size_t)jw * FF2 + f0), wv = *(const f32x4*)(cw + (size_t)jw * FF2 + FF + f0);
+        const f32x4 yg = pg + wg * ug, yv = pv + wv * uv;
+        unsigned long long o = (unsigned long long)pk2(pg8::silu_f(yg[0]) * yv[0], pg8::silu_f(yg[1]) * yv[1]) | ((unsigned long long)pk2(pg8::silu_f(yg[2]) * yv[2], pg8::silu_f(yg[3]) * yv[3]) << 32);
+        *(unsigned long long*)(Gm + ((size_t)pm * 256 + (which ? 255 : 0)) * FF + f0) = o;
     }
 }
 __device__ __forceinline__ void mixer_ew_phase(const bf16* R, bf16* Y, const float* cw, int gtid, int nthreads) {
@@ -630,6 +695,7 @@
 #ifndef PROBE_QKV
 #define PROBE_QKV 1
 #endif
+__device__ __forceinline__ int opaque_bx() { int b = blockIdx.x; asm volatile("" : "+s"(b)); return b; }
 typedef const __attribute__((address_space(4))) Args* CArgs;
 __device__ __forceinline__ CArgs get_args() { CArgs p = (CArgs)__builtin_amdgcn_kernarg_segment_ptr(); asm volatile("" : "+s"(p)); return p; }
 #define WSP(off) (a->ws + (off))
@@ -658,8 +724,8 @@
             if (r < I_QKV) { transpose_item(a->w_in, D, 3 * D, Win_t, a->conv_g, 0, scr, r, lane); continue; } r -= I_QKV;
             if (r < I_O) { transpose_item(a->w_o, D, D, Wo_t, nullptr, 0, scr, r, lane); continue; } r -= I_O;
             if (r < I_O) { transpose_item(a->w_out, D, D, Wout_t, nullptr, 0, scr, r, lane); continue; } r -= I_O;
-            if (r < I_UP) { transpose_item(a->w_up, D, FF2, WUP_T(0), a->ffn_g, 0, scr, r, lane); continue; } r -= I_UP;
-            if (r < I_UP) { transpose_item(a->w_up + (size_t)D * FF2, D, FF2, WUP_T(1), a->ffn_g + D, 0, scr, r, lane); continue; } r -= I_UP;
+            if (r < I_UP) { transpose_item(a->w_up, D, FF2, WUP_T(0), a->ffn_g, 2, scr, r, lane); continue; } r -= I_UP;
+            if (r < I_UP) { transpose_item(a->w_up + (size_t)D * FF2, D, FF2, WUP_T(1), a->ffn_g + D, 2, scr, r, lane); continue; } r -= I_UP;
             if (r < I_DN) { transpose_item(a->w_dn, FF, D, WDN_T(0), nullptr, 0, scr, r, lane); continue; } r -= I_DN;
             transpose_item(a->w_dn + (size_t)FF * D, FF, D, WDN_T(1), nullptr, 0, scr, r, lane);
         }
@@ -683,7 +749,7 @@
 
     {
         CArgs a = get_args();
-        pg8::Gemm g{(bf16*)WSP(WS_XB), (bf16*)WSP(WS_WQKV), M, 3 * D, D}; pg8::StaticOrder S; S.init(M, 3 * D, gridDim.x, blockIdx.x);
+        pg8::Gemm g{(bf16*)WSP(WS_XB), (bf16*)WSP(WS_WQKV), M, 3 * D, D}; pg8::StaticOrder S; S.init(M, 3 * D, gridDim.x, opaque_bx());
         pg8::EpiRope E{(bf16*)WSP(WS_Q), (bf16*)WSP(WS_K), (bf16*)WSP(WS_V), SSQ(0), (float*)WSP(WS_COS), (float*)WSP(WS_SIN), 0.125f * 1.4426950408889634f};
         for (int rep = 0; rep < PROBE_QKV; ++rep) pg8::gemm_phase<pg8::EpiRope, pg8::StaticOrder, true, true>(ldsl, g, S, E);
 #ifdef PROBE_KLOOP
@@ -710,7 +776,7 @@
     grid.sync();
     {
         CArgs a = get_args();
-        pg8::Gemm g{(bf16*)WSP(WS_O), (bf16*)WSP(WS_WO), M, D, D}; pg8::StaticOrder S; S.init(M, D, gridDim.x, blockIdx.x);
+        pg8::Gemm g{(bf16*)WSP(WS_O), (bf16*)WSP(WS_WO), M, D, D}; pg8::StaticOrder S; S.init(M, D, gridDim.x, opaque_bx());
         pg8::EpiRes<true> E{a->x, (bf16*)WSP(WS_XB), SSQ(1)};
         pg8::gemm_phase<pg8::EpiRes<true>, pg8::StaticOrder, true, true>(ldsl, g, S, E);
     }
@@ -719,7 +785,7 @@
     for (int layer = 0; layer < 2; ++layer) {
         if (layer == 1) {
             {   CArgs a = get_args();
-                pg8::Gemm g{(bf16*)WSP(WS_XB), (bf16*)WSP(WS_WIN), M, 3 * D, D}; pg8::StaticOrder S; S.init(M, 3 * D, gridDim.x, blockIdx.x);
+                pg8::Gemm g{(bf16*)WSP(WS_XB), (bf16*)WSP(WS_WIN), M, 3 * D, D}; pg8::StaticOrder S; S.init(M, 3 * D, gridDim.x, opaque_bx());
                 pg8::EpiScale E{(bf16*)WSP(WS_Q), 3 * D, SSQ(2), 0};
                 pg8::gemm_phase<pg8::EpiScale, pg8::StaticOrder, true, true>(ldsl, g, S, E); }
             grid.sync();
@@ -727,24 +793,23 @@
                 mixer_ew_phase((const bf16*)WSP(WS_Q), (bf16*)WSP(WS_O), a->conv_w, gtid, NT); }
             grid.sync();
             {   CArgs a = get_args();
-                pg8::Gemm g{(bf16*)WSP(WS_O), (bf16*)WSP(WS_WOUT), M, D, D}; pg8::StaticOrder S; S.init(M, D, gridDim.x, blockIdx.x);
+                pg8::Gemm g{(bf16*)WSP(WS_O), (bf16*)WSP(WS_WOUT), M, D, D}; pg8::StaticOrder S; S.init(M, D, gridDim.x, opaque_bx());
                 pg8::EpiRes<false> E{nullptr, (bf16*)WSP(WS_XB), SSQ(3)};
                 pg8::gemm_phase<pg8::EpiRes<false>, pg8::StaticOrder, true, true>(ldsl, g, S, E); }
             grid.sync();
         }
+        {   CArgs a = get_args();
+            pg8::Gemm g{(bf16*)WSP(WS_XB), WUP_T(layer), M, FF2, D}; pg8::StaticOrder S; S.init(M, FF2, gridDim.x, opaque_bx());
+            pg8::EpiFfn E{(bf16*)WSP(WS_G), SSQ(layer == 0 ? 1 : 3), a->ffn_cw + (size_t)layer * 3 * FF2, a->ffn_cb + (size_t)layer * FF2, (float*)WSP(WS_HU), (float*)WSP(WS_HP), ldsl + 131072};
+            pg8::gemm_phase<pg8::EpiFfn, pg8::StaticOrder, true, true>(ldsl, g, S, E); }
+        grid.sync();
+        {   CArgs a = get_args();
+            pg8::Gemm g{(bf16*)WSP(WS_G), WDN_T(layer), M, D, FF}; pg8::StaticOrder S; S.init(M, D, gridDim.x, opaque_bx());
+            {   int tid = threadIdx.x; asm volatile("" : "+v"(tid));
+                const float* cwl = a->ffn_cw + (size_t)layer * 3 * FF2;
 #pragma unroll 1
-        for (int hf = 0; hf < 2; ++hf) {
-            {   CArgs a = get_args();
-                pg8::Gemm g{(bf16*)WSP(WS_XB) + (size_t)hf * MH * D, WUP_T(layer), MH, FF2, D}; pg8::StaticOrder S; S.init(MH, FF2, gridDim.x, blockIdx.x);
-                pg8::EpiScale E{(bf16*)WSP(WS_U), FF2, SSQ(layer == 0 ? 1 : 3), hf * MH};
-                pg8::gemm_phase<pg8::EpiScale, pg8::StaticOrder, true, true>(ldsl, g, S, E); }
-            grid.sync();
-            {   CArgs a = get_args(); GEO();
-                for (int rep = 0; rep < PROBE_EW; ++rep) ffn_ew_phase((const bf16*)WSP(WS_U), (bf16*)WSP(WS_G) + (size_t)hf * MH * FF, a->ffn_cw + (size_t)layer * 3 * FF2, a->ffn_cb + (size_t)layer * FF2, gtid, NT); }
-            grid.sync();
-        }
-        {   CArgs a = get_args();
-            pg8::Gemm g{(bf16*)WSP(WS_G), WDN_T(layer), M, D, FF}; pg8::StaticOrder S; S.init(M, D, gridDim.x, blockIdx.x);
+                for (int i = 0;; ++i) { pg8::Unit u; if (!S.next(i, u)) break; ffn_fix_rows(u.pm, (bf16*)WSP(WS_G), (const float*)WSP(WS_HU), (const float*)WSP(WS_HP), cwl, tid); }
+                __threadfence(); __syncthreads(); }
             pg8::EpiRes<false> E{nullptr, (bf16*)WSP(WS_XB), SSQ(layer == 0 ? 2 : 4)};
             pg8::gemm_phase<pg8::EpiRes<false>, pg8::StaticOrder, true, true>(ldsl, g, S, E); }
         grid.sync();
```

After: 5.393 ms. 5.6% less time.
